# Kernel optimization log

Measured on AMD Instinct MI355X. Metric: run time of the kernel, lower is better.

The kernel has to match this reference:

```python
"""Hybrid diffusion / flow-matching backbone: DEPTH post-norm (DeepNorm) layers over latent tokens
x (BATCH, SEQ, D_MODEL) with an un-noised context prefix ctx (BATCH, CTX_LEN, D_MODEL) that passes
through the same layer weights. Conditioning c (BATCH, D_MODEL) for latents, learned c_ctx (D_MODEL,)
for context tokens, both through per-layer adaLN maps (shift, scale, gate for each sub-layer).
Even layers: bidirectional chunked gated DeltaNet heads + bidirectional chunkwise multi-scale
retention heads sharing one combined input projection and one output projection.
Odd layers: differential softmax attention with 2-D axial rotary positions on latent tokens.
Every layer ends with a gated ConvFFN (3x3 depthwise conv on the latent grid).
Context tokens read only context tokens; latent tokens read context + latent tokens.
Returns the latent stream (BATCH, SEQ, D_MODEL).
"""
import math
import jax, jax.numpy as jnp
from jax import lax
import numpy as np

D_MODEL = 1024
BATCH = 16
SEQ = 2048
DEPTH = 2

GRID_W = 64
CTX_LEN = 256

DN_HEADS = 4
DN_DK = 128
DN_DV = 128
DN_CONV = 3
DN_QKV = DN_HEADS * (2 * DN_DK + DN_DV)
RET_HEADS = 4
RET_DK = 128
RET_DV = 128
CHUNK = 64
EVEN_SIZES = (DN_QKV, DN_HEADS * DN_DV, 2 * DN_HEADS, 2 * DN_HEADS,
              RET_HEADS * RET_DK, RET_HEADS * RET_DK, RET_HEADS * RET_DV, RET_HEADS * RET_DV)
EVEN_IN = sum(EVEN_SIZES)
EVEN_MIX = DN_HEADS * DN_DV + RET_HEADS * RET_DV
DIFF_HEADS = 8
DIFF_HD = 64
DIFF_DV = 2 * DIFF_HD
ODD_IN = DIFF_HEADS * (4 * DIFF_HD + DIFF_DV)
ODD_MIX = DIFF_HEADS * DIFF_DV
Q_BLOCK = 128
D_FF = 2816
FFN_CONV = 3

ROPE_BASE = 10000.0
LN_EPS = 1e-5
NORM_EPS = 1e-6
DEEP_ALPHA = (2 * DEPTH) ** 0.25
DEEP_BETA = (8 * DEPTH) ** -0.25
N_EVEN = (DEPTH + 1) // 2
N_ODD = DEPTH // 2


def layer_norm(x, g, b):
    xf = x.astype(jnp.float32)
    mu = jnp.mean(xf, -1, keepdims=True)
    var = jnp.mean(jnp.square(xf - mu), -1, keepdims=True)
    y = (xf - mu) * lax.rsqrt(var + LN_EPS) * g.astype(jnp.float32) + b.astype(jnp.float32)
    return y.astype(x.dtype)


def rms_norm(x):
    xf = x.astype(jnp.float32)
    return xf * lax.rsqrt(jnp.mean(jnp.square(xf), -1, keepdims=True) + NORM_EPS)


def group_norm(x):
    xf = x.astype(jnp.float32)
    mu = jnp.mean(xf, -1, keepdims=True)
    var = jnp.mean(jnp.square(xf - mu), -1, keepdims=True)
    return (xf - mu) * lax.rsqrt(var + NORM_EPS)


def l2_normalize(x):
    xf = x.astype(jnp.float32)
    return xf * lax.rsqrt(jnp.sum(jnp.square(xf), -1, keepdims=True) + NORM_EPS)


def modulate(x, shift, scale):
    return x * (1 + scale) + shift


def to_heads(x, h):
    b, l, _ = x.shape
    return x.reshape(b, l, h, -1).transpose(0, 2, 1, 3)


def merge_heads(x):
    b, h, l, d = x.shape
    return x.transpose(0, 2, 1, 3).reshape(b, l, h * d)


def conv1d_centred(x, w):
    k = w.shape[0]
    p = k // 2
    l = x.shape[1]
    xp = jnp.pad(x, ((0, 0), (p, p), (0, 0)))
    out = xp[:, 0:l] * w[0]
    for i in range(1, k):
        out = out + xp[:, i:i + l] * w[i]
    return out


def dwconv2d_centred(x, w):
    k = w.shape[0]
    p = k // 2
    r, c = x.shape[1], x.shape[2]
    xp = jnp.pad(x, ((0, 0), (p, p), (p, p), (0, 0)))
    out = jnp.zeros_like(x)
    for i in range(k):
        for j in range(k):
            out = out + xp[:, i:i + r, j:j + c] * w[i, j]
    return out


def rope_1d(pos, dim):
    inv = ROPE_BASE ** (-jnp.arange(dim // 2, dtype=jnp.float32) / (dim // 2))
    return pos.astype(jnp.float32)[:, None] * inv[None]


def rope_2d(row, col, dim):
    n = dim // 4
    inv = ROPE_BASE ** (-jnp.arange(n, dtype=jnp.float32) / n)
    return jnp.concatenate([row.astype(jnp.float32)[:, None] * inv[None],
                            col.astype(jnp.float32)[:, None] * inv[None]], -1)


def apply_rotary(x, cos, sin):
    x1, x2 = jnp.split(x, 2, -1)
    return jnp.concatenate([x1 * cos - x2 * sin, x1 * sin + x2 * cos], -1)


def flip_seq(t):
    return jnp.flip(t, axis=2)


def gated_delta_chunked(q, k, v, log_a, beta, s0):
    """Gated delta rule S_t = a_t (I - b_t k_t k_t^T) S_{t-1} + b_t k_t v_t^T, o_t = S_t^T q_t,
    in chunked WY form. q,k (B,H,L,dk); v (B,H,L,dv); log_a, beta (B,H,L); s0 (B,H,dk,dv)."""
    f32 = jnp.float32
    q, k, v, log_a, beta = (t.astype(f32) for t in (q, k, v, log_a, beta))
    b, h, l, dk = q.shape
    dv = v.shape[-1]
    n = l // CHUNK
    q = q.reshape(b, h, n, CHUNK, dk)
    k = k.reshape(b, h, n, CHUNK, dk)
    v = v.reshape(b, h, n, CHUNK, dv)
    beta = beta.reshape(b, h, n, CHUNK)
    g = jnp.cumsum(log_a.reshape(b, h, n, CHUNK), -1)
    tri = jnp.tril(jnp.ones((CHUNK, CHUNK), bool))
    strict = jnp.tril(jnp.ones((CHUNK, CHUNK), bool), -1)
    dec_incl = jnp.exp(jnp.where(tri, g[..., :, None] - g[..., None, :], -jnp.inf))
    dec_strict = jnp.where(strict, dec_incl, 0.0)
    kb = k * beta[..., None]
    a_mat = jnp.einsum('bhnid,bhnjd->bhnij', kb, k) * dec_strict
    m_mat = a_mat + jnp.eye(CHUNK, dtype=f32)
    rhs = jnp.concatenate([v * beta[..., None], kb * jnp.exp(g)[..., None]], -1)
    sol = lax.linalg.triangular_solve(m_mat, rhs, left_side=True, lower=True, unit_diagonal=True)
    u_c, w_c = sol[..., :dv], sol[..., dv:]
    qk = jnp.einsum('bhnid,bhnjd->bhnij', q, k) * dec_incl
    q_g = q * jnp.exp(g)[..., None]
    k_g = k * jnp.exp(g[..., -1:] - g)[..., None]
    c_dec = jnp.exp(g[..., -1])
    xs = tuple(jnp.moveaxis(t, 2, 0) for t in (u_c, w_c, qk, q_g, k_g, c_dec))

    def step(s, inp):
        u_n, w_n, qk_n, qg_n, kg_n, cd_n = inp
        v_new = u_n - jnp.einsum('bhck,bhkv->bhcv', w_n, s)
        o = jnp.einsum('bhck,bhkv->bhcv', qg_n, s) + jnp.einsum('bhij,bhjv->bhiv', qk_n, v_new)
        s = cd_n[..., None, None] * s + jnp.einsum('bhck,bhcv->bhkv', kg_n, v_new)
        return s, o

    s, o = lax.scan(step, s0.astype(f32), xs)
    return jnp.moveaxis(o, 0, 2).reshape(b, h, l, dv), s


def retention_chunked(q, k, v, log_gamma, s0):
    """Retention o_n = sum_{m<=n} gamma^{n-m} (q_n.k_m) v_m in chunkwise-recurrent form.
    q,k (B,H,L,dk); v (B,H,L,dv); log_gamma (H,); s0 (B,H,dk,dv)."""
    f32 = jnp.float32
    q, k, v = (t.astype(f32) for t in (q, k, v))
    b, h, l, dk = q.shape
    dv = v.shape[-1]
    n = l // CHUNK
    q = q.reshape(b, h, n, CHUNK, dk)
    k = k.reshape(b, h, n, CHUNK, dk)
    v = v.reshape(b, h, n, CHUNK, dv)
    lg = log_gamma.astype(f32)[:, None]
    idx = jnp.arange(CHUNK, dtype=f32)
    rel = idx[:, None] - idx[None, :]
    dec = jnp.exp(jnp.where(rel >= 0, lg[:, :, None] * rel, -jnp.inf))
    o_in = jnp.einsum('bhnij,bhnjv->bhniv',
                      jnp.einsum('bhnid,bhnjd->bhnij', q, k) * dec[None, :, None], v)
    q_d = q * jnp.exp(lg * (idx + 1))[None, :, None, :, None]
    k_d = k * jnp.exp(lg * (CHUNK - 1 - idx))[None, :, None, :, None]
    c_dec = jnp.exp(lg[:, 0] * CHUNK)[None, :, None, None]
    xs = tuple(jnp.moveaxis(t, 2, 0) for t in (o_in, q_d, k_d, v))

    def step(s, inp):
        o_n, q_n, k_n, v_n = inp
        o = o_n + jnp.einsum('bhck,bhkv->bhcv', q_n, s)
        s = c_dec * s + jnp.einsum('bhck,bhcv->bhkv', k_n, v_n)
        return s, o

    s, o = lax.scan(step, s0.astype(f32), xs)
    return jnp.moveaxis(o, 0, 2).reshape(b, h, l, dv), s


def bidir_delta(q, k, v, log_a, beta, s_init):
    o_f, s_f = gated_delta_chunked(q, k, v, log_a[0], beta[0], s_init[0])
    o_b, s_b = gated_delta_chunked(flip_seq(q), flip_seq(k), flip_seq(v),
                                   flip_seq(log_a[1]), flip_seq(beta[1]), s_init[1])
    return o_f + flip_seq(o_b), (s_f, s_b)


def bidir_retention(q, k, v, log_gamma, s_init):
    o_f, s_f = retention_chunked(q, k, v, log_gamma[0], s_init[0])
    o_b, s_b = retention_chunked(flip_seq(q), flip_seq(k), flip_seq(v), log_gamma[1], s_init[1])
    return o_f + flip_seq(o_b), (s_f, s_b)


def even_mixer(h, hc, w_in, conv_w, a_log, dt_bias, norm_w, ret_decay, w_out, rot, need_ctx):
    """Gated DeltaNet heads + retention heads; one input projection, one output projection."""
    f32 = jnp.float32
    splits = np.cumsum(EVEN_SIZES)[:-1].tolist()

    def project(t, rot_t):
        bt, lt = t.shape[:2]
        qkv, z, a_raw, b_raw, rq, rk, rv, rg = jnp.split(t @ w_in, splits, -1)
        qkv = jax.nn.silu(conv1d_centred(qkv, conv_w))
        q, k, v = jnp.split(qkv, [DN_HEADS * DN_DK, 2 * DN_HEADS * DN_DK], -1)
        q = l2_normalize(to_heads(q, DN_HEADS)) * DN_DK ** -0.5
        k = l2_normalize(to_heads(k, DN_HEADS))
        v = to_heads(v, DN_HEADS)
        a_raw = a_raw.reshape(bt, lt, 2, DN_HEADS).transpose(2, 0, 3, 1).astype(f32)
        b_raw = b_raw.reshape(bt, lt, 2, DN_HEADS).transpose(2, 0, 3, 1).astype(f32)
        log_a = -jnp.exp(a_log.astype(f32))[:, None, :, None] * jax.nn.softplus(
            a_raw + dt_bias.astype(f32)[:, None, :, None])
        beta = jax.nn.sigmoid(b_raw)
        rq = rq.reshape(bt, lt, RET_HEADS, RET_DK)
        rk = rk.reshape(bt, lt, RET_HEADS, RET_DK)
        if rot_t is not None:
            rq = apply_rotary(rq, *rot_t)
            rk = apply_rotary(rk, *rot_t)
        rq = rq.transpose(0, 2, 1, 3)
        rk = rk.transpose(0, 2, 1, 3) * RET_DK ** -0.5
        rv = to_heads(rv, RET_HEADS)
        return (q, k, v, log_a, beta), (rq, rk, rv), z, rg

    def finish(o_dn, z, o_ret, g):
        dn = rms_norm(o_dn) * norm_w.astype(f32) * jax.nn.silu(to_heads(z, DN_HEADS).astype(f32))
        ret = merge_heads(group_norm(o_ret)) * jax.nn.silu(g.astype(f32))
        y = jnp.concatenate([merge_heads(dn), ret], -1)
        return y.astype(w_out.dtype) @ w_out

    log_gamma = -jnp.exp(ret_decay.astype(f32))
    dn_c, ret_c, z_c, g_c = project(hc, None)
    dn_l, ret_l, z_l, g_l = project(h, rot)
    bsz = h.shape[0]
    s0_dn = jnp.zeros((bsz, DN_HEADS, DN_DK, DN_DV), f32)
    s0_ret = jnp.zeros((bsz, RET_HEADS, RET_DK, RET_DV), f32)
    o_dn_c, st_dn = bidir_delta(*dn_c, (s0_dn, s0_dn))
    o_ret_c, st_ret = bidir_retention(*ret_c, log_gamma, (s0_ret, s0_ret))
    o_dn_l, _ = bidir_delta(*dn_l, st_dn)
    o_ret_l, _ = bidir_retention(*ret_l, log_gamma, st_ret)
    y = finish(o_dn_l, z_l, o_ret_l, g_l).astype(h.dtype)
    yc = finish(o_dn_c, z_c, o_ret_c, g_c).astype(h.dtype) if need_ctx else None
    return y, yc


def diff_mix(q, k, v, lam):
    """q (2,B,H,Lq,d), k (2,B,H,Lk,d), v (B,H,Lk,dv): (softmax(q1 k1) - lam softmax(q2 k2)) v."""
    s = jnp.einsum('cbhqd,cbhkd->cbhqk', q, k).astype(jnp.float32) * DIFF_HD ** -0.5
    p = jax.nn.softmax(s, -1)
    a = p[0] - lam * p[1]
    return jnp.einsum('bhqk,bhkd->bhqd', a.astype(v.dtype), v)


def odd_mixer(h, hc, w_qkv, lam_p, subln_w, w_out, rot, lambda_init, need_ctx):
    f32 = jnp.float32

    def project(t, rot_t):
        bt, lt = t.shape[:2]
        q, k, v = jnp.split(t @ w_qkv, [DIFF_HEADS * 2 * DIFF_HD, 2 * DIFF_HEADS * 2 * DIFF_HD], -1)
        q = q.reshape(bt, lt, DIFF_HEADS, 2, DIFF_HD)
        k = k.reshape(bt, lt, DIFF_HEADS, 2, DIFF_HD)
        if rot_t is not None:
            q = apply_rotary(q, *rot_t)
            k = apply_rotary(k, *rot_t)
        return q.transpose(3, 0, 2, 1, 4), k.transpose(3, 0, 2, 1, 4), to_heads(v, DIFF_HEADS)

    lp = lam_p.astype(f32)
    lam = jnp.exp(jnp.sum(lp[0] * lp[1])) - jnp.exp(jnp.sum(lp[2] * lp[3])) + lambda_init
    qc, kc, vc = project(hc, None)
    ql, kl, vl = project(h, rot)
    k_all = jnp.concatenate([kl, kc], axis=3)
    v_all = jnp.concatenate([vl, vc], axis=2)
    bsz, nh, l = ql.shape[1], ql.shape[2], ql.shape[3]
    nb = l // Q_BLOCK
    qb = ql.reshape(2, bsz, nh, nb, Q_BLOCK, DIFF_HD).transpose(3, 0, 1, 2, 4, 5)
    ob = lax.map(lambda qq: diff_mix(qq, k_all, v_all, lam), qb)
    o_l = ob.transpose(1, 2, 0, 3, 4).reshape(bsz, nh, l, DIFF_DV)

    def finish(o):
        o = rms_norm(o) * subln_w.astype(f32) * (1.0 - lambda_init)
        return (merge_heads(o).astype(w_out.dtype) @ w_out).astype(h.dtype)

    y = finish(o_l)
    yc = finish(diff_mix(qc, kc, vc, lam)) if need_ctx else None
    return y, yc


def conv_ffn(h, rows, w_gate, w_up, w_conv, w_down):
    """Gated MLP: down( silu(dwconv3x3(h W_gate)) * (h W_up) ); tokens laid out as (rows, L/rows)."""
    bt, lt, _ = h.shape
    a = h @ w_gate
    a = dwconv2d_centred(a.reshape(bt, rows, lt // rows, D_FF), w_conv).reshape(bt, lt, D_FF)
    return (jax.nn.silu(a) * (h @ w_up)) @ w_down


def setup_inputs(seed: int = 0) -> dict:
    key = jax.random.key(seed)
    ks = jax.random.split(key, 24)
    f32 = jnp.float32

    def nrm(k, shape, s):
        return jax.random.normal(k, shape, f32) * s

    x = nrm(ks[0], (BATCH, SEQ, D_MODEL), 1.0)
    c = nrm(ks[1], (BATCH, D_MODEL), 1.0)
    ctx = nrm(ks[2], (BATCH, CTX_LEN, D_MODEL), 1.0)
    c_ctx = nrm(ks[3], (D_MODEL,), 1.0)
    mod_w = nrm(ks[4], (DEPTH, D_MODEL, 6 * D_MODEL), 0.5 * D_MODEL ** -0.5)
    mod_b = nrm(ks[5], (DEPTH, 6 * D_MODEL), 0.02)
    ln_g = 1.0 + nrm(ks[6], (DEPTH, 2, D_MODEL), 0.02)
    ln_b = nrm(ks[7], (DEPTH, 2, D_MODEL), 0.02)
    e_w_in = nrm(ks[8], (N_EVEN, D_MODEL, EVEN_IN), D_MODEL ** -0.5)
    e_conv = nrm(ks[9], (N_EVEN, DN_CONV, DN_QKV), DN_CONV ** -0.5)
    e_a_log = jnp.log(jax.random.uniform(ks[10], (N_EVEN, 2, DN_HEADS), f32, 1.0, 16.0))
    dt = jnp.exp(jax.random.uniform(ks[11], (N_EVEN, 2, DN_HEADS), f32, math.log(1e-3), math.log(1e-1)))
    e_dt_bias = dt + jnp.log(-jnp.expm1(-dt))
    e_norm_w = 1.0 + nrm(ks[12], (N_EVEN, DN_DV), 0.02)
    base = jnp.log(-jnp.log1p(-jnp.power(2.0, -5.0 - jnp.arange(RET_HEADS, dtype=f32))))
    e_ret_decay = base + nrm(ks[13], (N_EVEN, 2, RET_HEADS), 0.05)
    e_w_out = nrm(ks[14], (N_EVEN, EVEN_MIX, D_MODEL), DEEP_BETA * EVEN_MIX ** -0.5)
    o_w_qkv = nrm(ks[15], (N_ODD, D_MODEL, ODD_IN), D_MODEL ** -0.5)
    o_lambda = nrm(ks[16], (N_ODD, 4, DIFF_HD), 0.1)
    o_subln_w = 1.0 + nrm(ks[17], (N_ODD, DIFF_DV), 0.02)
    o_w_out = nrm(ks[18], (N_ODD, ODD_MIX, D_MODEL), DEEP_BETA * ODD_MIX ** -0.5)
    f_w_gate = nrm(ks[19], (DEPTH, D_MODEL, D_FF), D_MODEL ** -0.5)
    f_w_up = nrm(ks[20], (DEPTH, D_MODEL, D_FF), D_MODEL ** -0.5)
    f_conv = nrm(ks[21], (DEPTH, FFN_CONV, FFN_CONV, D_FF), 1.0 / FFN_CONV)
    f_w_down = nrm(ks[22], (DEPTH, D_FF, D_MODEL), DEEP_BETA * D_FF ** -0.5)
    return {'x': x, 'c': c, 'ctx': ctx, 'c_ctx': c_ctx, 'mod_w': mod_w, 'mod_b': mod_b,
            'ln_g': ln_g, 'ln_b': ln_b, 'e_w_in': e_w_in, 'e_conv': e_conv, 'e_a_log': e_a_log,
            'e_dt_bias': e_dt_bias, 'e_norm_w': e_norm_w, 'e_ret_decay': e_ret_decay,
            'e_w_out': e_w_out, 'o_w_qkv': o_w_qkv, 'o_lambda': o_lambda, 'o_subln_w': o_subln_w,
            'o_w_out': o_w_out, 'f_w_gate': f_w_gate, 'f_w_up': f_w_up, 'f_conv': f_conv,
            'f_w_down': f_w_down}


def reference(x, c, ctx, c_ctx, mod_w, mod_b, ln_g, ln_b, e_w_in, e_conv, e_a_log, e_dt_bias,
              e_norm_w, e_ret_decay, e_w_out, o_w_qkv, o_lambda, o_subln_w, o_w_out,
              f_w_gate, f_w_up, f_conv, f_w_down):
    l = x.shape[1]
    rows = l // GRID_W
    pos = jnp.arange(l)
    ret_ang = rope_1d(pos, RET_DK)
    diff_ang = rope_2d(pos // GRID_W, pos % GRID_W, DIFF_HD)
    ret_rot = (jnp.cos(ret_ang)[None, :, None, :].astype(x.dtype),
               jnp.sin(ret_ang)[None, :, None, :].astype(x.dtype))
    diff_rot = (jnp.cos(diff_ang)[None, :, None, None, :].astype(x.dtype),
                jnp.sin(diff_ang)[None, :, None, None, :].astype(x.dtype))
    c_act = jax.nn.silu(c)
    cc_act = jax.nn.silu(c_ctx)
    for li in range(DEPTH):
        last = li == DEPTH - 1
        mod = (c_act @ mod_w[li] + mod_b[li])[:, None, :]
        modc = cc_act @ mod_w[li] + mod_b[li]
        sh_a, sc_a, g_a, sh_f, sc_f, g_f = jnp.split(mod, 6, -1)
        csh_a, csc_a, cg_a, csh_f, csc_f, cg_f = jnp.split(modc, 6, -1)
        h = modulate(x, sh_a, sc_a)
        hc = modulate(ctx, csh_a, csc_a)
        i = li // 2
        if li % 2 == 0:
            y, yc = even_mixer(h, hc, e_w_in[i], e_conv[i], e_a_log[i], e_dt_bias[i], e_norm_w[i],
                               e_ret_decay[i], e_w_out[i], ret_rot, not last)
        else:
            lambda_init = 0.8 - 0.6 * math.exp(-0.3 * li)
            y, yc = odd_mixer(h, hc, o_w_qkv[i], o_lambda[i], o_subln_w[i], o_w_out[i], diff_rot,
                              lambda_init, not last)
        x = layer_norm(DEEP_ALPHA * x + g_a * y, ln_g[li, 0], ln_b[li, 0])
        hf = modulate(x, sh_f, sc_f)
        x = layer_norm(DEEP_ALPHA * x + g_f * conv_ffn(hf, rows, f_w_gate[li], f_w_up[li], f_conv[li], f_w_down[li]),
                       ln_g[li, 1], ln_b[li, 1])
        if not last:
            ctx = layer_norm(DEEP_ALPHA * ctx + cg_a * yc, ln_g[li, 0], ln_b[li, 0])
            hcf = modulate(ctx, csh_f, csc_f)
            ctx = layer_norm(DEEP_ALPHA * ctx + cg_f * conv_ffn(hcf, 1, f_w_gate[li], f_w_up[li], f_conv[li], f_w_down[li]),
                             ln_g[li, 1], ln_b[li, 1])
    return x
```

## Files before the change

### kernel.hip

```cpp
#include <hip/hip_runtime.h>
#include <hip/hip_cooperative_groups.h>
#include <cstdio>
#include <cstdint>
namespace cg = cooperative_groups;

#define LAS __attribute__((address_space(3)))
typedef unsigned short bf16_t;
typedef short bf16x8 __attribute__((ext_vector_type(8)));
typedef short s16x4 __attribute__((ext_vector_type(4)));
typedef float f32x4 __attribute__((ext_vector_type(4)));
typedef float f32x2 __attribute__((ext_vector_type(2)));
typedef float f32x16 __attribute__((ext_vector_type(16)));
typedef unsigned u32x4 __attribute__((ext_vector_type(4)));
typedef unsigned u32x2 __attribute__((ext_vector_type(2)));
typedef __bf16 bf16x2_t __attribute__((ext_vector_type(2)));

constexpr int D = 1024, NB = 16, SEQL = 2048, CTXL = 256;
constexpr int ML = NB * SEQL, MC = NB * CTXL, MT = ML + MC;
constexpr int DFF = 2816;
constexpr int NWAVES = 8, NTHREADS = 512;
constexpr float LN_EPS = 1e-5f, NORM_EPS = 1e-6f;
constexpr float DEEP_ALPHA = 1.41421356237309515f;
constexpr float LAMBDA_INIT1 = 0.8f - 0.6f * 0.74081822068171788f;
constexpr float ATT_C2 = 0.125f * 1.4426950408889634f;

constexpr size_t MiB = 1u << 20;
constexpr size_t WS_CTL = 0;
constexpr size_t WS_MOD = 128 * 1024;
constexpr size_t WS_RETCS = 1 * MiB;
constexpr size_t WS_DIFFCS = 2 * MiB;
constexpr size_t WS_XRC = 3 * MiB;
constexpr size_t WS_WGU = 19 * MiB;
constexpr size_t WS_WD = 30 * MiB;
constexpr size_t WS_H = 35 * MiB + 512 * 1024;
constexpr size_t WS_BIG = 107 * MiB + 512 * 1024;
constexpr size_t WS_WIN = WS_BIG;
constexpr size_t WS_WOUT0 = WS_BIG + 8 * MiB + 512 * 1024;
constexpr size_t WS_QKVR = 118 * MiB;
constexpr size_t WS_Z = 226 * MiB;
constexpr size_t WS_RQ = 262 * MiB, WS_RK = 298 * MiB, WS_RV = 334 * MiB, WS_RG = 370 * MiB;
constexpr size_t WS_AB = 406 * MiB;
constexpr size_t WS_O3 = 409 * MiB;
constexpr size_t WS_G = WS_BIG;
constexpr size_t WS_U = WS_BIG + 198 * MiB;
constexpr size_t WS_Q1 = WS_BIG, WS_K1 = WS_BIG + 72 * MiB, WS_VT = WS_BIG + 144 * MiB, WS_Y1 = WS_BIG + 216 * MiB;
constexpr size_t WS_WQK1 = 400 * MiB, WS_WV1 = 404 * MiB, WS_WO1 = 406 * MiB;
constexpr size_t WS_END = WS_U + 198 * MiB;
static_assert(WS_END <= 512 * MiB, "ws map");
constexpr int LDS_BYTES = 147456;

__device__ __forceinline__ unsigned cvtpk(float lo, float hi) { f32x2 v = {lo, hi}; bf16x2_t b = __builtin_convertvector(v, bf16x2_t); return __builtin_bit_cast(unsigned, b); }
__device__ __forceinline__ bf16_t f2bf(float f) { return (bf16_t)(cvtpk(f, 0.f) & 0xffffu); }
__device__ __forceinline__ float bf2f(unsigned short b) { return __uint_as_float(((unsigned)b) << 16); }
__device__ __forceinline__ float bflo(unsigned w) { return __uint_as_float(w << 16); }
__device__ __forceinline__ float bfhi(unsigned w) { return __uint_as_float(w & 0xffff0000u); }
__device__ __forceinline__ float silu_f(float x) { return x / (1.f + __expf(-x)); }
__device__ __forceinline__ float sigmoid_f(float x) { return 1.f / (1.f + __expf(-x)); }
__device__ __forceinline__ float wave_sum(float v) {
#pragma unroll
    for (int o = 1; o < 64; o <<= 1) v += __shfl_xor(v, o);
    return v;
}
__device__ __forceinline__ int crow(int r, int hi) { return (r & 3) + 8 * (r >> 2) + 4 * hi; }

namespace pg8 {
constexpr int BM = 256, BK = 64, HALF = 128, HTB = HALF * BK * 2, STAGE_BYTES = 8 * HTB, NXCD = 8, WGM = 8;
__host__ __device__ __forceinline__ int lds_byte(int r, int c) { const int st = (r >> 4) * 2 + (c >> 5), rr = r & 15, cc = c & 31, ob = rr * 64 + cc * 2; return st * 1024 + (ob ^ (((ob >> 9) & 1) << 5)); }
__host__ __device__ __forceinline__ void stage_rc(int b, int& R, int& C) { const int st = b / 1024, sb = b % 1024, swz = sb ^ (((sb >> 9) & 1) << 5); R = (st >> 1) * 16 + swz / 64; C = (st & 1) * 32 + (swz % 64) / 2; }
__host__ __device__ __forceinline__ int perm32(int rho) { const int n = rho >> 4, i = rho & 15; return 8 * (i >> 2) + 4 * n + (i & 3); }

struct Unit { int pm, pn, g; };
struct GemmDesc { const bf16_t* A; const bf16_t* Bt; int nM, nN; };

struct Order {
    const bf16_t *A0, *B0, *A1, *B1; int nM0, nN0, nM1, nN1; int K, G, c; int nwg0, nwg1;
    __device__ void init(int K_, int G_, int c_, GemmDesc g0) { K = K_; G = G_; c = c_; A0 = g0.A; B0 = g0.Bt; nM0 = g0.nM; nN0 = g0.nN; A1 = g0.A; B1 = g0.Bt; nM1 = 1; nN1 = 1; nwg0 = g0.nM * g0.nN; nwg1 = 0; }
    __device__ void init2(int K_, int G_, int c_, GemmDesc g0, GemmDesc g1) { K = K_; G = G_; c = c_; A0 = g0.A; B0 = g0.Bt; nM0 = g0.nM; nN0 = g0.nN; A1 = g1.A; B1 = g1.Bt; nM1 = g1.nM; nN1 = g1.nN; nwg0 = nM0 * nN0; nwg1 = nM1 * nN1; }
    __device__ bool next(int i, Unit& u) const {
        long L = (long)i * G + c; if (L >= nwg0 + nwg1) return false;
        int gi = 0, nwg = nwg0; if (L >= nwg0) { gi = 1; L -= nwg0; nwg = nwg1; }
        const int nM = gi ? nM1 : nM0, nN = gi ? nN1 : nN0;
        int wgid = (int)L; { const int q = nwg / NXCD, r = nwg % NXCD, xcd = wgid % NXCD, off = wgid / NXCD; wgid = (xcd < r ? xcd * (q + 1) : r * (q + 1) + (xcd - r) * q) + off; }
        const int nig = WGM * nN, gid = wgid / nig, fm = gid * WGM, gsz = (nM - fm) < WGM ? (nM - fm) : WGM;
        u.pm = fm + ((wgid % nig) % gsz); u.pn = (wgid % nig) / gsz; u.g = gi; return true;
    }
    __device__ __forceinline__ const char* abase(const Unit& u) const { return (const char*)(u.g ? A1 : A0) + (size_t)u.pm * (size_t)(BM * 2) * K; }
    __device__ __forceinline__ const char* bbase(const Unit& u) const { return (const char*)(u.g ? B1 : B0) + (size_t)u.pn * (size_t)(BM * 2) * K; }
};

template <class Epi, bool SP2 = true>
__device__ __forceinline__ void gemm_phase(LAS unsigned char* lds, const Order& S, const Epi& E) {
    const int tid = threadIdx.x, wid = __builtin_amdgcn_readfirstlane(tid >> 6), lane = tid & 63, wr = wid >> 2, wc = wid & 3, fr = lane & 15, fq = lane >> 4;
    const int K = S.K, nt = K / BK;
    unsigned voffA[2], voffB[2];
#pragma unroll
    for (int i = 0; i < 2; ++i) { int R, C; stage_rc(tid * 16 + i * 8192, R, C); const int Rb = Epi::PERM ? ((R & ~31) + perm32(R & 31)) : R;
        voffA[i] = (unsigned)(R * K + C) * 2u; voffB[i] = (unsigned)(Rb * K + C) * 2u; }
    const size_t kstep = (size_t)(BK * 2);
    const size_t hstep = (size_t)HALF * K * 2;
    const unsigned ldsw = (unsigned)wid * 1024u;
    const int aoff = lds_byte(wr * 64 + fr, fq * 8), boff = lds_byte(wc * 32 + fr, fq * 8);
#define PG8_SA(b, h) (((b) * 2 + (h)) * HTB)
#define PG8_SB(b, h) ((4 + (b) * 2 + (h)) * HTB)
#define PG8_STAGE(bufoff, gbase, voff) do { _Pragma("unroll") for (int _i = 0; _i < 2; ++_i) \
        __builtin_amdgcn_global_load_lds((const unsigned*)((const char*)(gbase) + (voff)[_i]), (LAS unsigned*)(lds + (bufoff) + ldsw + _i * 8192), 16, 0, 0); } while (0)
#define PG8_LDA(dst, b, h) do { _Pragma("unroll") for (int m = 0; m < 4; ++m) _Pragma("unroll") for (int k = 0; k < 2; ++k) dst[m][k] = *(const LAS bf16x8*)(lds + PG8_SA(b, h) + aoff + m * 2048 + k * 1024); } while (0)
#define PG8_LDB(dst, b, h) do { _Pragma("unroll") for (int n = 0; n < 2; ++n) _Pragma("unroll") for (int k = 0; k < 2; ++k) dst[n][k] = *(const LAS bf16x8*)(lds + PG8_SB(b, h) + boff + n * 2048 + k * 1024); } while (0)
#define PG8_MMA(ai, bj, At, Bt) do { __builtin_amdgcn_s_setprio(1); _Pragma("unroll") for (int m = 0; m < 4; ++m) _Pragma("unroll") for (int n = 0; n < 2; ++n) _Pragma("unroll") for (int k = 0; k < 2; ++k) \
        acc[ai][bj][m][n] = __builtin_amdgcn_mfma_f32_16x16x32_bf16(Bt[n][k], At[m][k], acc[ai][bj][m][n], 0, 0, 0); __builtin_amdgcn_s_setprio(0); } while (0)
#define PG8_WAIT_V(n) asm volatile("s_waitcnt vmcnt(" #n ")" ::: "memory")
#define PG8_WAIT_L(n) asm volatile("s_waitcnt lgkmcnt(" #n ")" ::: "memory")
#define PG8_BAR __builtin_amdgcn_s_barrier()
#define PG8_SCHED __builtin_amdgcn_sched_barrier(0)
    Unit cur, nxt; int ui = 0;
    if (!S.next(0, cur)) return;
    f32x4 acc[2][2][4][2];
#pragma unroll
    for (int a = 0; a < 2; ++a)
#pragma unroll
        for (int b = 0; b < 2; ++b)
#pragma unroll
            for (int m = 0; m < 4; ++m)
#pragma unroll
                for (int n = 0; n < 2; ++n) acc[a][b][m][n] = (f32x4){0.f, 0.f, 0.f, 0.f};
    bf16x8 At[4][2], B0[2][2], B1[2][2];
    const char* cA = S.abase(cur); const char* cB = S.bbase(cur);
    if constexpr (SP2) {
        PG8_STAGE(PG8_SB(0, 0), cB, voffB); PG8_STAGE(PG8_SB(0, 1), cB + hstep, voffB); PG8_STAGE(PG8_SA(0, 0), cA, voffA); PG8_STAGE(PG8_SA(0, 1), cA + hstep, voffA);
        if (wr == 1) PG8_BAR;
        PG8_WAIT_V(2); PG8_BAR;
        PG8_STAGE(PG8_SB(1, 0), cB + kstep, voffB); PG8_STAGE(PG8_SA(1, 0), cA + kstep, voffA); PG8_STAGE(PG8_SB(1, 1), cB + hstep + kstep, voffB);
        PG8_WAIT_V(6); PG8_BAR;
    } else {
        PG8_STAGE(PG8_SB(0, 0), cB, voffB); PG8_STAGE(PG8_SA(0, 0), cA, voffA); PG8_STAGE(PG8_SB(0, 1), cB + hstep, voffB); PG8_STAGE(PG8_SA(0, 1), cA + hstep, voffA);
        if (wr == 1) PG8_BAR;
        PG8_WAIT_V(4); PG8_BAR;
        PG8_STAGE(PG8_SB(1, 0), cB + kstep, voffB); PG8_STAGE(PG8_SA(1, 0), cA + kstep, voffA); PG8_STAGE(PG8_SB(1, 1), cB + hstep + kstep, voffB);
        PG8_WAIT_V(6); PG8_BAR;
    }
    for (;;) {
        const bool has_next = S.next(ui + 1, nxt);
        const char* nA = has_next ? S.abase(nxt) : cA; const char* nB = has_next ? S.bbase(nxt) : cB;
        for (int t = 0; t < nt; t += 2) {
            const bool last = (t == nt - 2);
            const char* a1 = cA + (size_t)(t + 1) * kstep;
            const char* a2 = last ? nA : cA + (size_t)(t + 2) * kstep; const char* b2 = last ? nB : cB + (size_t)(t + 2) * kstep;
            const char* a3 = a2 + kstep; const char* b3 = b2 + kstep;
            if constexpr (SP2) {
            PG8_LDB(B0, 0, 0); PG8_LDB(B1, 0, 1); PG8_SCHED; PG8_LDA(At, 0, 0); PG8_STAGE(PG8_SA(1, 1), a1 + hstep, voffA);
            PG8_WAIT_V(8); PG8_WAIT_L(0); PG8_BAR; PG8_MMA(0, 0, At, B0); PG8_MMA(0, 1, At, B1); PG8_BAR; PG8_SCHED;
            PG8_LDA(At, 0, 1); PG8_STAGE(PG8_SB(0, 0), b2, voffB); PG8_STAGE(PG8_SB(0, 1), b2 + hstep, voffB); PG8_STAGE(PG8_SA(0, 0), a2, voffA);
            PG8_WAIT_V(8); PG8_WAIT_L(0); PG8_BAR; PG8_MMA(1, 0, At, B0); PG8_MMA(1, 1, At, B1); PG8_BAR; PG8_SCHED;
            PG8_LDB(B0, 1, 0); PG8_LDB(B1, 1, 1); PG8_SCHED; PG8_LDA(At, 1, 0); PG8_STAGE(PG8_SA(0, 1), a2 + hstep, voffA);
            PG8_WAIT_V(8); PG8_WAIT_L(0); PG8_BAR; PG8_MMA(0, 0, At, B0); PG8_MMA(0, 1, At, B1); PG8_BAR; PG8_SCHED;
            PG8_LDA(At, 1, 1); PG8_STAGE(PG8_SB(1, 0), b3, voffB); PG8_STAGE(PG8_SB(1, 1), b3 + hstep, voffB); PG8_STAGE(PG8_SA(1, 0), a3, voffA);
            PG8_WAIT_V(8); PG8_WAIT_L(0); PG8_BAR; PG8_MMA(1, 0, At, B0); PG8_MMA(1, 1, At, B1); PG8_BAR; PG8_SCHED;
            } else {
            PG8_LDB(B0, 0, 0); PG8_SCHED; PG8_LDA(At, 0, 0); PG8_STAGE(PG8_SA(1, 1), a1 + hstep, voffA);
            PG8_WAIT_L(8); PG8_BAR; PG8_WAIT_L(0); PG8_MMA(0, 0, At, B0); PG8_BAR; PG8_SCHED;
            PG8_LDB(B1, 0, 1); PG8_STAGE(PG8_SB(0, 0), b2, voffB);
            PG8_BAR; PG8_WAIT_L(0); PG8_MMA(0, 1, At, B1); PG8_BAR;
            PG8_LDA(At, 0, 1); PG8_STAGE(PG8_SA(0, 0), a2, voffA);
            PG8_BAR; PG8_WAIT_L(0); PG8_MMA(1, 0, At, B0); PG8_BAR; PG8_SCHED;
            PG8_STAGE(PG8_SB(0, 1), b2 + hstep, voffB);
            PG8_WAIT_V(6); PG8_BAR; PG8_MMA(1, 1, At, B1); PG8_BAR;
            PG8_LDB(B0, 1, 0); PG8_SCHED; PG8_LDA(At, 1, 0); PG8_STAGE(PG8_SA(0, 1), a2 + hstep, voffA);
            PG8_WAIT_L(8); PG8_BAR; PG8_WAIT_L(0); PG8_MMA(0, 0, At, B0); PG8_BAR; PG8_SCHED;
            PG8_LDB(B1, 1, 1); PG8_STAGE(PG8_SB(1, 0), b3, voffB);
            PG8_BAR; PG8_WAIT_L(0); PG8_MMA(0, 1, At, B1); PG8_BAR;
            PG8_LDA(At, 1, 1); PG8_STAGE(PG8_SA(1, 0), a3, voffA);
            PG8_BAR; PG8_WAIT_L(0); PG8_MMA(1, 0, At, B0); PG8_BAR; PG8_SCHED;
            PG8_STAGE(PG8_SB(1, 1), b3 + hstep, voffB);
            PG8_WAIT_V(6); PG8_BAR; PG8_MMA(1, 1, At, B1); PG8_BAR;
            }
        }
        if (wr == 0) PG8_BAR;
        E(acc, cur, wr, wc, fr, fq);
        if (!has_next) break;
#pragma unroll
        for (int a = 0; a < 2; ++a)
#pragma unroll
            for (int b = 0; b < 2; ++b)
#pragma unroll
                for (int m = 0; m < 4; ++m)
#pragma unroll
                    for (int n = 0; n < 2; ++n) acc[a][b][m][n] = (f32x4){0.f, 0.f, 0.f, 0.f};
        cur = nxt; cA = nA; cB = nB; ++ui;
        if (wr == 1) PG8_BAR;
    }
    PG8_WAIT_V(0);
    PG8_BAR;
#undef PG8_SA
#undef PG8_SB
#undef PG8_STAGE
#undef PG8_LDA
#undef PG8_LDB
#undef PG8_MMA
#undef PG8_WAIT_V
#undef PG8_WAIT_L
#undef PG8_BAR
#undef PG8_SCHED
}
}
namespace epi {
using pg8::Unit; using pg8::BM; using pg8::HALF;
__device__ __forceinline__ void rot8(f32x4& v0, f32x4& v1, const f32x4 a, const f32x4 b) {
    float x, y;
    x = v0[0]; y = v0[1]; v0[0] = x * a[0] - y * a[1]; v0[1] = x * a[1] + y * a[0];
    x = v0[2]; y = v0[3]; v0[2] = x * a[2] - y * a[3]; v0[3] = x * a[3] + y * a[2];
    x = v1[0]; y = v1[1]; v1[0] = x * b[0] - y * b[1]; v1[1] = x * b[1] + y * b[0];
    x = v1[2]; y = v1[3]; v1[2] = x * b[2] - y * b[3]; v1[3] = x * b[3] + y * b[2];
}
__device__ __forceinline__ u32x4 pack8(const f32x4 v0, const f32x4 v1) { u32x4 w; w.x = cvtpk(v0[0], v0[1]); w.y = cvtpk(v0[2], v0[3]); w.z = cvtpk(v1[0], v1[1]); w.w = cvtpk(v1[2], v1[3]); return w; }

struct EpiIn {
    static constexpr bool PERM = true;
    bf16_t *QKVR, *Z, *RQ, *RK, *RV, *RG; const float* retcs;
    __device__ __forceinline__ void operator()(const f32x4 (&acc)[2][2][4][2], const Unit& u, int wr, int wc, int fr, int fq) const {
        bf16_t* base; int ldc, colt; bool rot = false; float sc = 1.f;
        if (u.pn < 6) { base = QKVR; ldc = 1536; colt = u.pn * 256; }
        else { const int t = (u.pn - 6) >> 1; colt = ((u.pn - 6) & 1) * 256; ldc = 512; base = t == 0 ? Z : t == 1 ? RQ : t == 2 ? RK : t == 3 ? RV : RG;
               rot = (t == 1 || t == 2) && (u.pm < ML / 256); if (t == 2) sc = 0.088388347648318447f; }
        const int row0 = u.pm * BM + wr * 64 + fr, col0 = colt + wc * 32 + 8 * fq;
#pragma unroll
        for (int ai = 0; ai < 2; ++ai)
#pragma unroll
            for (int m = 0; m < 4; ++m) { const int row = row0 + ai * HALF + m * 16; const int pos = row & (SEQL - 1);
#pragma unroll
                for (int bj = 0; bj < 2; ++bj) { f32x4 v0 = acc[ai][bj][m][0], v1 = acc[ai][bj][m][1]; const int c = col0 + bj * HALF;
                    if (rot) { const f32x4* cs = (const f32x4*)(retcs + ((size_t)pos * 64 + ((c & 127) >> 1)) * 2); rot8(v0, v1, cs[0], cs[1]); }
                    v0 = v0 * sc; v1 = v1 * sc;
                    *(u32x4*)(base + (size_t)row * ldc + c) = pack8(v0, v1); } }
    }
};
struct EpiQKV1 {
    static constexpr bool PERM = true;
    bf16_t *Q1, *K1, *VT; const float* diffcs;
    __device__ __forceinline__ void operator()(const f32x4 (&acc)[2][2][4][2], const Unit& u, int wr, int wc, int fr, int fq) const {
        if (u.g == 1) {
            const int row0 = u.pm * BM + wr * 64 + fr, col0 = u.pn * BM + wc * 32 + 8 * fq;
#pragma unroll
            for (int ai = 0; ai < 2; ++ai)
#pragma unroll
                for (int m = 0; m < 4; ++m) { const int row = row0 + ai * HALF + m * 16;
#pragma unroll
                    for (int bj = 0; bj < 2; ++bj) *(u32x4*)(VT + (size_t)row * MT + col0 + bj * HALF) = pack8(acc[ai][bj][m][0], acc[ai][bj][m][1]); }
            return;
        }
        bf16_t* base = (u.pn < 4) ? Q1 : K1; const int colt = (u.pn & 3) * 256; const float sc = (u.pn < 4) ? ATT_C2 : 1.f; const bool rot = u.pm < ML / 256;
        const int row0 = u.pm * BM + wr * 64 + fr, col0 = colt + wc * 32 + 8 * fq;
#pragma unroll
        for (int ai = 0; ai < 2; ++ai)
#pragma unroll
            for (int m = 0; m < 4; ++m) { const int row = row0 + ai * HALF + m * 16; const int pos = row & (SEQL - 1);
#pragma unroll
                for (int bj = 0; bj < 2; ++bj) { f32x4 v0 = acc[ai][bj][m][0], v1 = acc[ai][bj][m][1]; const int c = col0 + bj * HALF;
                    if (rot) { const f32x4* cs = (const f32x4*)(diffcs + ((size_t)pos * 32 + ((c & 63) >> 1)) * 2); rot8(v0, v1, cs[0], cs[1]); }
                    v0 = v0 * sc; v1 = v1 * sc;
                    *(u32x4*)(base + (size_t)row * 1024 + c) = pack8(v0, v1); } }
    }
};
struct EpiGU {
    static constexpr bool PERM = true;
    bf16_t *G, *U;
    __device__ __forceinline__ void operator()(const f32x4 (&acc)[2][2][4][2], const Unit& u, int wr, int wc, int fr, int fq) const {
        bf16_t* base = (u.pn < 11) ? G : U; const int colt = (u.pn < 11 ? u.pn : u.pn - 11) * 256;
        const int row0 = u.pm * BM + wr * 64 + fr, col0 = colt + wc * 32 + 8 * fq;
#pragma unroll
        for (int ai = 0; ai < 2; ++ai)
#pragma unroll
            for (int m = 0; m < 4; ++m) { const int row = row0 + ai * HALF + m * 16;
#pragma unroll
                for (int bj = 0; bj < 2; ++bj) *(u32x4*)(base + (size_t)row * DFF + col0 + bj * HALF) = pack8(acc[ai][bj][m][0], acc[ai][bj][m][1]); }
    }
};
struct EpiRes {
    static constexpr bool PERM = false;
    const float *xinL, *xinC; float *outL, *outC; const float* gate;
    __device__ __forceinline__ void operator()(const f32x4 (&acc)[2][2][4][2], const Unit& u, int wr, int wc, int fr, int fq) const {
        const bool lat = u.pm < ML / 256; const int mr = lat ? (u.pm >> 3) : 16;
        const float* xin = lat ? xinL : xinC - (size_t)ML * D; float* out = lat ? outL : outC - (size_t)ML * D;
        const float* gp = gate + (size_t)mr * 6144;
        const int col0 = u.pn * BM + wc * 32 + 4 * fq;
#pragma unroll
        for (int bj = 0; bj < 2; ++bj)
#pragma unroll
            for (int n = 0; n < 2; ++n) { const int c = col0 + bj * HALF + n * 16; const f32x4 gv = *(const f32x4*)(gp + c);
#pragma unroll
                for (int ai = 0; ai < 2; ++ai)
#pragma unroll
                    for (int m = 0; m < 4; ++m) { const size_t off = (size_t)(u.pm * BM + ai * HALF + wr * 64 + m * 16 + fr) * D + c;
                        const f32x4 xv = *(const f32x4*)(xin + off); *(f32x4*)(out + off) = xv * DEEP_ALPHA + gv * acc[ai][bj][m][n]; } }
    }
};
}
struct Args {
    const float* in[23];
    float* out; unsigned char* ws;
};
struct Ctx {
    LAS unsigned char* lds; int tid, lane, wave, G, vcu, bid;
    const Args* a;
};
#define IN_X 0
#define IN_C 1
#define IN_CTX 2
#define IN_CCTX 3
#define IN_MODW 4
#define IN_MODB 5
#define IN_LNG 6
#define IN_LNB 7
#define IN_EWIN 8
#define IN_ECONV 9
#define IN_EALOG 10
#define IN_EDTB 11
#define IN_ENORMW 12
#define IN_ERETD 13
#define IN_EWOUT 14
#define IN_OWQKV 15
#define IN_OLAM 16
#define IN_OSUBLN 17
#define IN_OWOUT 18
#define IN_FWG 19
#define IN_FWU 20
#define IN_FCONV 21
#define IN_FWD 22

template <class Map>
__device__ __forceinline__ void transpose_item(const float* W, int ldw, int K, bf16_t* WT, LAS float* scr, int item, int nblk, int lane, Map map) {
    const int kb = item / nblk, nb = item % nblk, k0 = 64 * kb, n0 = 32 * nb;
    const int sc = map(n0 + (lane & 31));
#pragma unroll 8
    for (int i = 0; i < 32; ++i) { const int kk = 2 * i + (lane >> 5); scr[kk * 33 + (lane & 31)] = sc >= 0 ? W[(size_t)(k0 + kk) * ldw + sc] : 0.f; }
    asm volatile("s_waitcnt lgkmcnt(0)" ::: "memory");
    const int c = lane & 7;
#pragma unroll
    for (int j = 0; j < 4; ++j) { const int n = (lane >> 3) + 8 * j; const LAS float* s = scr + (8 * c) * 33 + n;
        u32x4 o; o.x = cvtpk(s[0 * 33], s[1 * 33]); o.y = cvtpk(s[2 * 33], s[3 * 33]); o.z = cvtpk(s[4 * 33], s[5 * 33]); o.w = cvtpk(s[6 * 33], s[7 * 33]);
        *(u32x4*)(WT + (size_t)(n0 + n) * K + k0 + 8 * c) = o; }
    asm volatile("s_waitcnt lgkmcnt(0)" ::: "memory");
}
struct MapId { int off; __device__ int operator()(int n) const { return n + off; } };
struct MapWin {
    __device__ int operator()(int n) const {
        if (n < 2048) return n;
        if (n < 3072) { const int t = (n - 2048) >> 9, e = (n - 2048) & 511, hh = e >> 7, w = e & 127, p = w >> 1, s = w & 1; return (t == 0 ? 2064 : 2576) + hh * 128 + p + 64 * s; }
        if (n < 3584) return 3088 + (n - 3072);
        return 3600 + (n - 3584);
    }
};
struct MapQK1 {
    __device__ int operator()(int n) const { const int blk = n >> 6, e = n & 63, p = e >> 1, s = e & 1; return blk * 64 + p + 32 * s; }
};
struct MapGU { __device__ int operator()(int n) const { return n; } };

__device__ __forceinline__ void p0_weights_l0(const Ctx& C) {
    LAS float* scr = (LAS float*)(C.lds + C.wave * 16384);
    const int gw = C.vcu * NWAVES + C.wave, NGW = C.G * NWAVES;
    const Args& A = *C.a; unsigned char* ws = A.ws;
    constexpr int I_IN = 16 * 128, I_OUT = 16 * 32, I_G = 16 * 88, I_D = 44 * 32;
    for (int it = gw; it < I_IN + I_OUT + 2 * I_G + I_D; it += NGW) {
        int r = it;
        if (r < I_IN) { transpose_item(A.in[IN_EWIN], 4112, 1024, (bf16_t*)(ws + WS_WIN), scr, r, 128, C.lane, MapWin{}); continue; } r -= I_IN;
        if (r < I_OUT) { transpose_item(A.in[IN_EWOUT], 1024, 1024, (bf16_t*)(ws + WS_WOUT0), scr, r, 32, C.lane, MapId{0}); continue; } r -= I_OUT;
        if (r < I_G) { transpose_item(A.in[IN_FWG], DFF, 1024, (bf16_t*)(ws + WS_WGU), scr, r, 88, C.lane, MapId{0}); continue; } r -= I_G;
        if (r < I_G) { transpose_item(A.in[IN_FWU], DFF, 1024, (bf16_t*)(ws + WS_WGU) + (size_t)DFF * 1024, scr, r, 88, C.lane, MapId{0}); continue; } r -= I_G;
        transpose_item(A.in[IN_FWD], 1024, DFF, (bf16_t*)(ws + WS_WD), scr, r, 32, C.lane, MapId{0});
    }
}
__device__ __forceinline__ void p_weights_l1(const Ctx& C) {
    LAS float* scr = (LAS float*)(C.lds + C.wave * 16384);
    const int gw = C.vcu * NWAVES + C.wave, NGW = C.G * NWAVES;
    const Args& A = *C.a; unsigned char* ws = A.ws;
    constexpr int I_QK = 16 * 64, I_V = 16 * 32, I_O = 16 * 32, I_G = 16 * 88, I_D = 44 * 32;
    const float* fg = A.in[IN_FWG] + (size_t)1024 * DFF; const float* fu = A.in[IN_FWU] + (size_t)1024 * DFF; const float* fd = A.in[IN_FWD] + (size_t)DFF * 1024;
    for (int it = gw; it < I_QK + I_V + I_O + 2 * I_G + I_D; it += NGW) {
        int r = it;
        if (r < I_QK) { transpose_item(A.in[IN_OWQKV], 3072, 1024, (bf16_t*)(ws + WS_WQK1), scr, r, 64, C.lane, MapQK1{}); continue; } r -= I_QK;
        if (r < I_V) { transpose_item(A.in[IN_OWQKV], 3072, 1024, (bf16_t*)(ws + WS_WV1), scr, r, 32, C.lane, MapId{2048}); continue; } r -= I_V;
        if (r < I_O) { transpose_item(A.in[IN_OWOUT], 1024, 1024, (bf16_t*)(ws + WS_WO1), scr, r, 32, C.lane, MapId{0}); continue; } r -= I_O;
        if (r < I_G) { transpose_item(fg, DFF, 1024, (bf16_t*)(ws + WS_WGU), scr, r, 88, C.lane, MapId{0}); continue; } r -= I_G;
        if (r < I_G) { transpose_item(fu, DFF, 1024, (bf16_t*)(ws + WS_WGU) + (size_t)DFF * 1024, scr, r, 88, C.lane, MapId{0}); continue; } r -= I_G;
        transpose_item(fd, 1024, DFF, (bf16_t*)(ws + WS_WD), scr, r, 32, C.lane, MapId{0});
    }
}
__device__ __forceinline__ void p0_mod(const Ctx& C) {
    const Args& A = *C.a; float* MOD = (float*)(A.ws + WS_MOD);
    LAS float* act = (LAS float*)(C.lds + 65536) + C.wave * (17 * 128);
    LAS float* red = (LAS float*)(C.lds);
    for (int task = C.bid; task < 2 * 96; task += C.G) {
        const int l = task / 96, cg_ = task % 96, col = cg_ * 64 + C.lane, k0 = C.wave * 128;
        for (int e = C.lane; e < 17 * 128; e += 64) { const int r = e >> 7, k = e & 127; const float v = r < 16 ? A.in[IN_C][r * 1024 + k0 + k] : A.in[IN_CCTX][k0 + k]; act[e] = silu_f(v); }
        asm volatile("s_waitcnt lgkmcnt(0)" ::: "memory");
        float acc[17];
#pragma unroll
        for (int r = 0; r < 17; ++r) acc[r] = 0.f;
        const float* wp = A.in[IN_MODW] + ((size_t)l * 1024 + k0) * 6144 + col;
#pragma unroll 4
        for (int k = 0; k < 128; ++k) { const float w = wp[(size_t)k * 6144];
#pragma unroll
            for (int r = 0; r < 17; ++r) acc[r] += act[r * 128 + k] * w; }
#pragma unroll
        for (int r = 0; r < 17; ++r) red[(C.wave * 17 + r) * 64 + C.lane] = acc[r];
        __syncthreads();
        for (int e = C.tid; e < 17 * 64; e += NTHREADS) { const int r = e >> 6, cc = e & 63; float s = 0.f;
#pragma unroll
            for (int w = 0; w < 8; ++w) s += red[(w * 17 + r) * 64 + cc];
            MOD[((size_t)l * 17 + r) * 6144 + cg_ * 64 + cc] = s + A.in[IN_MODB][l * 6144 + cg_ * 64 + cc]; }
        __syncthreads();
    }
}
__device__ __forceinline__ void sincos_rev(float ang, float& c, float& s) {
    const double rev = (double)ang * 0.15915494309189533577; const float fr = (float)(rev - floor(rev));
    s = __builtin_amdgcn_sinf(fr); c = __builtin_amdgcn_cosf(fr);
}
__device__ __forceinline__ void p0_tables(const Ctx& C) {
    const Args& A = *C.a; float* rcs = (float*)(A.ws + WS_RETCS); float* dcs = (float*)(A.ws + WS_DIFFCS);
    const int gt = C.bid * NTHREADS + C.tid, NT = C.G * NTHREADS;
    for (int e = gt; e < 2048 * 64; e += NT) { const int pos = e >> 6, p = e & 63; const float inv = exp2f(-(float)p * (13.287712379549449f / 64.f)); float c, s; sincos_rev((float)pos * inv, c, s); rcs[2 * e] = c; rcs[2 * e + 1] = s; }
    for (int e = gt; e < 2048 * 32; e += NT) { const int pos = e >> 5, p = e & 31; const float inv = exp2f(-(float)(p & 15) * (13.287712379549449f / 16.f));
        const float pp = (float)(p < 16 ? (pos >> 6) : (pos & 63)); float c, s; sincos_rev(pp * inv, c, s); dcs[2 * e] = c; dcs[2 * e + 1] = s; }
    if (gt == 0) { const float* lp = A.in[IN_OLAM]; float s01 = 0.f, s23 = 0.f; for (int i = 0; i < 64; ++i) { s01 += lp[i] * lp[64 + i]; s23 += lp[128 + i] * lp[192 + i]; }
        ((float*)(A.ws + WS_CTL))[0] = __expf(s01) - __expf(s23) + LAMBDA_INIT1; }
}

__device__ __forceinline__ void p1_modulate_ab(const Ctx& C) {
    const Args& A = *C.a; const float* MOD = (const float*)(A.ws + WS_MOD); bf16_t* H = (bf16_t*)(A.ws + WS_H); float* AB = (float*)(A.ws + WS_AB);
    LAS float* wab = (LAS float*)C.lds;
    for (int e = C.tid; e < 16 * 1024; e += NTHREADS) { const int k = e >> 4, j = e & 15; wab[j * 1024 + k] = A.in[IN_EWIN][(size_t)k * 4112 + 2048 + j]; }
    __syncthreads();
    const int gw = C.vcu * NWAVES + C.wave, NGW = C.G * NWAVES;
    for (int row = gw; row < MT; row += NGW) {
        const bool lat = row < ML; const float* xr = lat ? A.in[IN_X] + (size_t)row * D : A.in[IN_CTX] + (size_t)(row - ML) * D;
        const float* mp = MOD + (size_t)(lat ? (row >> 11) : 16) * 6144;
        f32x4 hv[4];
#pragma unroll
        for (int j = 0; j < 4; ++j) { const int c = 4 * C.lane + 256 * j; const f32x4 xv = *(const f32x4*)(xr + c), sh = *(const f32x4*)(mp + c), sc = *(const f32x4*)(mp + 1024 + c);
            hv[j] = xv * (sc + 1.f) + sh; u32x2 w; w.x = cvtpk(hv[j][0], hv[j][1]); w.y = cvtpk(hv[j][2], hv[j][3]); *(u32x2*)(H + (size_t)row * D + c) = w; }
        float mine = 0.f;
#pragma unroll 2
        for (int q = 0; q < 16; ++q) { float s = 0.f;
#pragma unroll
            for (int j = 0; j < 4; ++j) { const f32x4 w = *(const LAS f32x4*)(wab + q * 1024 + 4 * C.lane + 256 * j); s += hv[j][0] * w[0] + hv[j][1] * w[1] + hv[j][2] * w[2] + hv[j][3] * w[3]; }
            s = wave_sum(s); mine = (C.lane == q) ? s : mine; }
        if (C.lane < 16) AB[(size_t)row * 16 + C.lane] = mine;
    }
    __syncthreads();
}
__device__ __forceinline__ void p_ln(const Ctx& C, int nrows, const float* lng, const float* lnb, const float* modbase  , int shoff, int scoff, bool want_h) {
    const Args& A = *C.a; bf16_t* H = (bf16_t*)(A.ws + WS_H);
    const int gw = C.vcu * NWAVES + C.wave, NGW = C.G * NWAVES;
    f32x4 gv[4], bv[4];
#pragma unroll
    for (int j = 0; j < 4; ++j) { const int c = 4 * C.lane + 256 * j; gv[j] = *(const f32x4*)(lng + c); bv[j] = *(const f32x4*)(lnb + c); }
    for (int row = gw; row < nrows; row += NGW) {
        const bool lat = row < ML; float* xr = lat ? A.out + (size_t)row * D : (float*)(A.ws + WS_XRC) + (size_t)(row - ML) * D;
        f32x4 v[4]; float s = 0.f;
#pragma unroll
        for (int j = 0; j < 4; ++j) { v[j] = *(const f32x4*)(xr + 4 * C.lane + 256 * j); s += (v[j][0] + v[j][1]) + (v[j][2] + v[j][3]); }
        const float mean = wave_sum(s) * (1.f / D); float s2 = 0.f;
#pragma unroll
        for (int j = 0; j < 4; ++j) { v[j] = v[j] - mean; s2 += (v[j][0] * v[j][0] + v[j][1] * v[j][1]) + (v[j][2] * v[j][2] + v[j][3] * v[j][3]); }
        const float rstd = rsqrtf(wave_sum(s2) * (1.f / D) + LN_EPS);
        const float* mp = modbase ? modbase + (size_t)(lat ? (row >> 11) : 16) * 6144 : nullptr;
#pragma unroll
        for (int j = 0; j < 4; ++j) { const int c = 4 * C.lane + 256 * j; const f32x4 y = v[j] * rstd * gv[j] + bv[j]; *(f32x4*)(xr + c) = y;
            if (want_h) { const f32x4 sh = *(const f32x4*)(mp + shoff + c), sc = *(const f32x4*)(mp + scoff + c); const f32x4 h = y * (sc + 1.f) + sh;
                u32x2 w; w.x = cvtpk(h[0], h[1]); w.y = cvtpk(h[2], h[3]); *(u32x2*)(H + (size_t)row * D + c) = w; } }
    }
}
__device__ __forceinline__ void p5_finish(const Ctx& C) {
    const Args& A = *C.a; bf16_t* Y = (bf16_t*)(A.ws + WS_H);
    const bf16_t* O0 = (const bf16_t*)A.out; const bf16_t* O1 = O0 + (size_t)MT * 512; const bf16_t* O2 = O1 + (size_t)MT * 512; const bf16_t* O3 = (const bf16_t*)(A.ws + WS_O3);
    const bf16_t* Z = (const bf16_t*)(A.ws + WS_Z); const bf16_t* RG = (const bf16_t*)(A.ws + WS_RG);
    const int gw = C.vcu * NWAVES + C.wave, NGW = C.G * NWAVES;
    const int kind = C.lane >> 5, c0 = (C.lane & 31) * 16;
    float nw[16];
#pragma unroll
    for (int e = 0; e < 16; ++e) nw[e] = A.in[IN_ENORMW][(c0 & 127) + e];
    for (int row = gw; row < MT; row += NGW) {
        const bf16_t* pa = (kind ? O2 : O0) + (size_t)row * 512 + c0; const bf16_t* pb = (kind ? O3 : O1) + (size_t)row * 512 + c0; const bf16_t* pg = (kind ? RG : Z) + (size_t)row * 512 + c0;
        float o[16], gt[16];
#pragma unroll
        for (int q = 0; q < 2; ++q) { const u32x4 a = *(const u32x4*)(pa + 8 * q), b = *(const u32x4*)(pb + 8 * q), g = *(const u32x4*)(pg + 8 * q);
#pragma unroll
            for (int e = 0; e < 4; ++e) { o[8 * q + 2 * e] = bflo(a[e]) + bflo(b[e]); o[8 * q + 2 * e + 1] = bfhi(a[e]) + bfhi(b[e]); gt[8 * q + 2 * e] = bflo(g[e]); gt[8 * q + 2 * e + 1] = bfhi(g[e]); } }
        float s = 0.f, ss = 0.f;
#pragma unroll
        for (int e = 0; e < 16; ++e) { s += o[e]; }
        s += __shfl_xor(s, 1); s += __shfl_xor(s, 2); s += __shfl_xor(s, 4);
        const float mu = kind ? s * (1.f / 128.f) : 0.f;
#pragma unroll
        for (int e = 0; e < 16; ++e) { o[e] -= mu; ss += o[e] * o[e]; }
        ss += __shfl_xor(ss, 1); ss += __shfl_xor(ss, 2); ss += __shfl_xor(ss, 4);
        const float rn = rsqrtf(ss * (1.f / 128.f) + NORM_EPS);
        u32x4 w[2];
#pragma unroll
        for (int q = 0; q < 2; ++q)
#pragma unroll
            for (int e = 0; e < 4; ++e) { const int i0 = 8 * q + 2 * e; const float y0 = o[i0] * rn * (kind ? 1.f : nw[i0]) * silu_f(gt[i0]), y1 = o[i0 + 1] * rn * (kind ? 1.f : nw[i0 + 1]) * silu_f(gt[i0 + 1]); w[q][e] = cvtpk(y0, y1); }
        bf16_t* yp = Y + (size_t)row * D + kind * 512 + c0;
        *(u32x4*)(yp) = w[0]; *(u32x4*)(yp + 8) = w[1];
    }
}
__device__ __forceinline__ f32x4 ld4bf(const bf16_t* p) { const u32x2 w = *(const u32x2*)p; return (f32x4){bflo(w.x), bfhi(w.x), bflo(w.y), bfhi(w.y)}; }
__device__ __forceinline__ void p_conv(const Ctx& C, int li, bool with_ctx) {
    const Args& A = *C.a; const bf16_t* G = (const bf16_t*)(A.ws + WS_G); bf16_t* U = (bf16_t*)(A.ws + WS_U);
    const float* cw = A.in[IN_FCONV] + (size_t)li * 9 * DFF;
    const int gw = C.vcu * NWAVES + C.wave, NGW = C.G * NWAVES;
    const int ntask = (NB * 32 + (with_ctx ? NB * 4 : 0)) * 11;
    for (int task = gw; task < ntask; task += NGW) {
        const int cb = task % 11, st = task / 11; const int ch0 = cb * 256 + C.lane * 4;
        int tok0, W, c_start; bool up, dn;
        if (st < NB * 32) { const int b = st >> 5, rr = st & 31; tok0 = b * SEQL + rr * 64; W = 64; c_start = 0; up = rr > 0; dn = rr < 31; }
        else { const int s2 = st - NB * 32, b = s2 >> 2, sg = s2 & 3; tok0 = ML + b * CTXL + sg * 64; W = 256; c_start = sg * 64; up = false; dn = false; }
        f32x4 w[9];
#pragma unroll
        for (int q = 0; q < 9; ++q) w[q] = *(const f32x4*)(cw + q * DFF + ch0);
        const f32x4 zero = {0.f, 0.f, 0.f, 0.f};
        const bf16_t* gp = G + (size_t)tok0 * DFF + ch0;
        f32x4 P[3], Cc[3], N[3];
#define LDCOL(dst, cc) do { const int c_ = (cc); const bool ok_ = (c_start + c_) >= 0 && (c_start + c_) < W; const bf16_t* q_ = gp + (ptrdiff_t)c_ * DFF; \
        dst[0] = (ok_ && up) ? ld4bf(q_ - (ptrdiff_t)64 * DFF) : zero; dst[1] = ok_ ? ld4bf(q_) : zero; dst[2] = (ok_ && dn) ? ld4bf(q_ + (ptrdiff_t)64 * DFF) : zero; } while (0)
        LDCOL(P, -1); LDCOL(Cc, 0); LDCOL(N, 1);
        for (int cc = 0; cc < 64; ++cc) {
            f32x4 NN[3]; LDCOL(NN, cc + 2);
            bf16_t* up_ = U + (size_t)(tok0 + cc) * DFF + ch0; const f32x4 uv = ld4bf(up_);
            f32x4 a = zero;
#pragma unroll
            for (int di = 0; di < 3; ++di) a += w[di * 3 + 0] * P[di] + w[di * 3 + 1] * Cc[di] + w[di * 3 + 2] * N[di];
            u32x2 o; o.x = cvtpk(silu_f(a[0]) * uv[0], silu_f(a[1]) * uv[1]); o.y = cvtpk(silu_f(a[2]) * uv[2], silu_f(a[3]) * uv[3]); *(u32x2*)up_ = o;
#pragma unroll
            for (int di = 0; di < 3; ++di) { P[di] = Cc[di]; Cc[di] = N[di]; N[di] = NN[di]; }
        }
#undef LDCOL
    }
}
namespace scan {
constexpr int LDK = 136, LDC = 72;
constexpr int S_ST = 0, S_K = 34816, S_Q = 52224, S_ACOL = 69632, S_QKM = 86016, S_TM = 95232, S_KBG = 104448, S_VB = 122880, S_CW = 141312, S_GS = 145920, S_BS = 146176;
constexpr int R_QD = 69632, R_KDT = 87040, R_VT = 105472, R_PM = 123904;
static_assert(S_BS + 256 <= LDS_BYTES && R_PM + 9216 <= LDS_BYTES, "scan LDS map");
#define MFMA32(a, b, c) __builtin_amdgcn_mfma_f32_32x32x16_bf16((a), (b), (c), 0, 0, 0)
template <int KS>
__device__ __forceinline__ void mm(f32x16& acc, const LAS bf16_t* A, int lda, const LAS bf16_t* Bt, int ldb, int lane) {
    const LAS bf16_t* pa = A + (lane & 31) * lda + 8 * (lane >> 5); const LAS bf16_t* pb = Bt + (lane & 31) * ldb + 8 * (lane >> 5);
#pragma unroll
    for (int ks = 0; ks < KS; ++ks) { const bf16x8 a = *(const LAS bf16x8*)(pa + 16 * ks); const bf16x8 b = *(const LAS bf16x8*)(pb + 16 * ks); acc = MFMA32(a, b, acc); }
}
__device__ __forceinline__ f32x16 zero16() { f32x16 z;
#pragma unroll
    for (int i = 0; i < 16; ++i) z[i] = 0.f; return z; }
__device__ __forceinline__ void unpack16(const u32x4 a, const u32x4 b, float (&f)[16]) {
#pragma unroll
    for (int e = 0; e < 4; ++e) { f[2 * e] = bflo(a[e]); f[2 * e + 1] = bfhi(a[e]); f[8 + 2 * e] = bflo(b[e]); f[8 + 2 * e + 1] = bfhi(b[e]); }
}
__device__ __forceinline__ void st16(LAS bf16_t* p, const float (&f)[16], float s) {
    u32x4 a, b;
#pragma unroll
    for (int e = 0; e < 4; ++e) { a[e] = cvtpk(f[2 * e] * s, f[2 * e + 1] * s); b[e] = cvtpk(f[8 + 2 * e] * s, f[8 + 2 * e + 1] * s); }
    *(LAS u32x4*)p = a; *(LAS u32x4*)(p + 8) = b;
}
__device__ __forceinline__ void conv16(float (&y)[16], const bf16_t* p, bool okm, bool okp, const LAS float* cw) {
    const u32x4 z = {0u, 0u, 0u, 0u};
    const u32x4 c0 = *(const u32x4*)p, c1 = *(const u32x4*)(p + 8);
    const u32x4 m0 = okm ? *(const u32x4*)(p - 1536) : z, m1 = okm ? *(const u32x4*)(p - 1536 + 8) : z;
    const u32x4 p0 = okp ? *(const u32x4*)(p + 1536) : z, p1 = okp ? *(const u32x4*)(p + 1536 + 8) : z;
    float xm[16], xc[16], xp[16]; unpack16(m0, m1, xm); unpack16(c0, c1, xc); unpack16(p0, p1, xp);
#pragma unroll
    for (int e = 0; e < 16; ++e) { const float a = xm[e] * cw[e] + xc[e] * cw[384 + e] + xp[e] * cw[768 + e]; y[e] = silu_f(a); }
}
__device__ __forceinline__ float dppA0(float v) { return __builtin_bit_cast(float, __builtin_amdgcn_mov_dpp(__builtin_bit_cast(int, v), 0xA0, 0xF, 0xF, true)); }
__device__ __forceinline__ float dppF5(float v) { return __builtin_bit_cast(float, __builtin_amdgcn_mov_dpp(__builtin_bit_cast(int, v), 0xF5, 0xF, 0xF, true)); }

__device__ __forceinline__ void dn_chain(const Ctx& C, int b, int h, int dir) {
    const Args& A = *C.a;
#define DN_PTRS(lds) LAS bf16_t* St = (LAS bf16_t*)((lds) + S_ST); LAS bf16_t* Kt = (LAS bf16_t*)((lds) + S_K); LAS bf16_t* Qt = (LAS bf16_t*)((lds) + S_Q); \
    LAS float* Acol = (LAS float*)((lds) + S_ACOL); LAS bf16_t* QKm = (LAS bf16_t*)((lds) + S_QKM); LAS bf16_t* Tm = (LAS bf16_t*)((lds) + S_TM); \
    LAS bf16_t* KBG = (LAS bf16_t*)((lds) + S_KBG); LAS bf16_t* VB = (LAS bf16_t*)((lds) + S_VB); LAS float* CW = (LAS float*)((lds) + S_CW); \
    LAS float* GS = (LAS float*)((lds) + S_GS); LAS float* BS = (LAS float*)((lds) + S_BS);
    const bf16_t* QKVR = (const bf16_t*)(A.ws + WS_QKVR); const float* AB = (const float*)(A.ws + WS_AB);
    bf16_t* OUT = (bf16_t*)A.out + (size_t)dir * MT * 512;
    const int tid0 = C.tid, wid = C.wave, lane0 = C.lane;
    { DN_PTRS(C.lds) const int tid = tid0;
    for (int e = tid; e < 1152; e += NTHREADS) { const int tap = e / 384, rem = e % 384, seg = rem >> 7, ee = rem & 127; CW[e] = A.in[IN_ECONV][tap * 1536 + seg * 512 + h * 128 + ee]; }
    for (int e = tid; e < 8704; e += NTHREADS) ((LAS unsigned*)St)[e] = 0u; (void)Kt; (void)Qt; (void)Acol; (void)QKm; (void)Tm; (void)KBG; (void)VB; (void)GS; (void)BS; }
    f32x16 accS[2]; accS[0] = zero16(); accS[1] = zero16();
    const float Aexp = __expf(A.in[IN_EALOG][dir * 4 + h]), dtb = A.in[IN_EDTB][dir * 4 + h];
    const int mt = wid >> 2, nt = wid & 3;
    __syncthreads();
    for (int n = 0; n < 36; ++n) {
        int zoff = 0; asm volatile("" : "+s"(zoff));
        LAS unsigned char* lds = C.lds + zoff; DN_PTRS(lds)
        const int tid = tid0 + zoff, lane = lane0 + zoff, r = lane & 31, hh = lane >> 5, ti = tid >> 3, tj = tid & 7;
        int seq0, Lseq, cidx;
        if (n < 4) { cidx = dir ? 3 - n : n; seq0 = ML + b * CTXL; Lseq = CTXL; } else { const int m_ = n - 4; cidx = dir ? 31 - m_ : m_; seq0 = b * SEQL; Lseq = SEQL; }
        const int base = seq0 + cidx * 64;
        if (wid == 0) {
            const int row = base + (dir ? 63 - lane : lane);
            const float av = AB[(size_t)row * 16 + dir * 4 + h] + dtb, bv = AB[(size_t)row * 16 + 8 + dir * 4 + h];
            const float sp = av > 20.f ? av : log1pf(__expf(av));
            float la = -Aexp * sp;
#pragma unroll
            for (int d = 1; d < 64; d <<= 1) { const float t = __shfl_up(la, d); if (lane >= d) la += t; }
            GS[lane] = la; BS[lane] = sigmoid_f(bv);
        }
        float q[16], k[16], v[16];
        {
            const int tokrow = base + (dir ? 63 - ti : ti); const bool okm = tokrow - 1 >= seq0, okp = tokrow + 1 < seq0 + Lseq;
            const bf16_t* p = QKVR + (size_t)tokrow * 1536 + h * 128 + tj * 16;
            conv16(q, p, okm, okp, CW + tj * 16); asm volatile("" ::: "memory"); conv16(k, p + 512, okm, okp, CW + 128 + tj * 16); asm volatile("" ::: "memory"); conv16(v, p + 1024, okm, okp, CW + 256 + tj * 16);
            float sq = 0.f, sk = 0.f;
#pragma unroll
            for (int e = 0; e < 16; ++e) { sq += q[e] * q[e]; sk += k[e] * k[e]; }
            sq += __shfl_xor(sq, 1); sq += __shfl_xor(sq, 2); sq += __shfl_xor(sq, 4);
            sk += __shfl_xor(sk, 1); sk += __shfl_xor(sk, 2); sk += __shfl_xor(sk, 4);
            const float rq = rsqrtf(sq + NORM_EPS) * 0.088388347648318447f, rk = rsqrtf(sk + NORM_EPS);
#pragma unroll
            for (int e = 0; e < 16; ++e) { q[e] *= rq; k[e] *= rk; }
        }
        __syncthreads();
        const float g_i = GS[ti], beta_i = BS[ti], g_last = GS[63]; const float eg = __expf(g_i);
        st16(Kt + ti * LDK + tj * 16, k, 1.f); st16(Qt + ti * LDK + tj * 16, q, 1.f);
        { const float sb = beta_i * eg;
#pragma unroll
          for (int e = 0; e < 16; ++e) { KBG[(tj * 16 + e) * LDC + ti] = f2bf(k[e] * sb); VB[(tj * 16 + e) * LDC + ti] = f2bf(v[e] * beta_i); } }
        __syncthreads();
        {
            const int w4 = wid & 3, cm = w4 >> 1, cn = w4 & 1;
            if (!(cm == 0 && cn == 1)) {
                f32x16 acc = zero16();
                mm<8>(acc, (wid < 4 ? Kt : Qt) + 32 * cm * LDK, LDK, Kt + 32 * cn * LDK, LDK, lane);
                const int jj = 32 * cn + r; const float gj = GS[jj];
#pragma unroll
                for (int reg = 0; reg < 16; ++reg) { const int ii = 32 * cm + crow(reg, hh); const float dec = __expf(fminf(GS[ii] - gj, 0.f));
                    if (wid < 4) { if (ii > jj) Acol[jj * 64 + (ii & 1) * 32 + (ii >> 1)] = BS[ii] * acc[reg] * dec; }
                    else QKm[ii * LDC + jj] = f2bf(ii >= jj ? acc[reg] * dec : 0.f); }
            } else if (wid >= 4) {
#pragma unroll
                for (int reg = 0; reg < 16; ++reg) QKm[crow(reg, hh) * LDC + 32 + r] = 0;
            }
        }
        __syncthreads();
        st16(Qt + ti * LDK + tj * 16, q, eg);
#ifndef NO_TSOLVE
        if (wid < 2) {
            const int col = tid >> 1, p = tid & 1; const LAS float* ap = Acol + p * 32;
            float x[32];
#pragma unroll
            for (int ii = 0; ii < 32; ++ii) x[ii] = (2 * ii + p == col) ? 1.f : 0.f;
#pragma unroll
            for (int j = 0; j < 63; ++j) {
                const float xv = x[j >> 1]; const float xj = (j & 1) ? dppF5(xv) : dppA0(xv);
                if ((j & 1) == 0) { const float a0 = ap[j * 64 + (j >> 1)]; x[j >> 1] -= (p == 1) ? a0 * xj : 0.f; }
#pragma unroll
                for (int ii = (j >> 1) + 1; ii < 32; ++ii) x[ii] -= ap[j * 64 + ii] * xj;
                asm volatile("" ::: "memory");
            }
#pragma unroll
            for (int ii = 0; ii < 32; ++ii) Tm[(2 * ii + p) * LDC + col] = f2bf(x[ii]);
        }
#endif
        __syncthreads();
        f32x16 uacc = zero16();
        {
            mm<4>(uacc, Tm + 32 * mt * LDC, LDC, VB + 32 * nt * LDC, LDC, lane);
            f32x16 wacc = zero16(); mm<4>(wacc, Tm + 32 * mt * LDC, LDC, KBG + 32 * nt * LDC, LDC, lane);
#pragma unroll
            for (int reg = 0; reg < 16; ++reg) Kt[(32 * mt + crow(reg, hh)) * LDK + 32 * nt + r] = f2bf(-wacc[reg]);
        }
        __syncthreads();
        {
            mm<8>(uacc, Kt + 32 * mt * LDK, LDK, St + 32 * nt * LDK, LDK, lane);
#pragma unroll
            for (int q4 = 0; q4 < 4; ++q4) { u32x2 w; w.x = cvtpk(uacc[4 * q4], uacc[4 * q4 + 1]); w.y = cvtpk(uacc[4 * q4 + 2], uacc[4 * q4 + 3]);
                *(LAS u32x2*)(KBG + (32 * nt + r) * LDC + 32 * mt + 8 * q4 + 4 * hh) = w; }
            const float ek = __expf(g_last - g_i);
#pragma unroll
            for (int e = 0; e < 16; ++e) VB[(tj * 16 + e) * LDC + ti] = f2bf(k[e] * ek);
        }
        const float cd = __expf(g_last);
        __syncthreads();
        {
            f32x16 oacc = zero16();
            mm<8>(oacc, Qt + 32 * mt * LDK, LDK, St + 32 * nt * LDK, LDK, lane);
            mm<4>(oacc, QKm + 32 * mt * LDC, LDC, KBG + 32 * nt * LDC, LDC, lane);
#pragma unroll
            for (int reg = 0; reg < 16; ++reg) { const int ii = 32 * mt + crow(reg, hh); const int row = base + (dir ? 63 - ii : ii);
                OUT[(size_t)row * 512 + h * 128 + 32 * nt + r] = f2bf(oacc[reg]); }
#pragma unroll
            for (int t = 0; t < 2; ++t) { const int kt = mt * 2 + t; accS[t] = accS[t] * cd; mm<4>(accS[t], VB + 32 * kt * LDC, LDC, KBG + 32 * nt * LDC, LDC, lane); }
        }
        __syncthreads();
#pragma unroll
        for (int t = 0; t < 2; ++t) { const int kt = mt * 2 + t;
#pragma unroll
            for (int q4 = 0; q4 < 4; ++q4) { u32x2 w; w.x = cvtpk(accS[t][4 * q4], accS[t][4 * q4 + 1]); w.y = cvtpk(accS[t][4 * q4 + 2], accS[t][4 * q4 + 3]);
                *(LAS u32x2*)(St + (32 * nt + r) * LDK + 32 * kt + 8 * q4 + 4 * hh) = w; } }
    }
    __syncthreads();
}

__device__ __forceinline__ void ret_chain(const Ctx& C, int b, int h, int dir) {
    const Args& A = *C.a;
#define RET_PTRS(lds) LAS bf16_t* St = (LAS bf16_t*)((lds) + S_ST); LAS bf16_t* Kt = (LAS bf16_t*)((lds) + S_K); LAS bf16_t* Qt = (LAS bf16_t*)((lds) + S_Q); \
    LAS bf16_t* QD = (LAS bf16_t*)((lds) + R_QD); LAS bf16_t* KDt = (LAS bf16_t*)((lds) + R_KDT); LAS bf16_t* Vt = (LAS bf16_t*)((lds) + R_VT); LAS bf16_t* Pm = (LAS bf16_t*)((lds) + R_PM);
    const bf16_t* RQ = (const bf16_t*)(A.ws + WS_RQ); const bf16_t* RK = (const bf16_t*)(A.ws + WS_RK); const bf16_t* RV = (const bf16_t*)(A.ws + WS_RV);
    bf16_t* OUT = dir == 0 ? (bf16_t*)A.out + (size_t)2 * MT * 512 : (bf16_t*)(A.ws + WS_O3);
    const int tid0 = C.tid, wid = C.wave, lane0 = C.lane;
    for (int e = tid0; e < 8704; e += NTHREADS) ((LAS unsigned*)(C.lds + S_ST))[e] = 0u;
    f32x16 accS[2]; accS[0] = zero16(); accS[1] = zero16();
    const float lg = -__expf(A.in[IN_ERETD][dir * 4 + h]);
    const float cdec = __expf(lg * 64.f), eqi = __expf(lg * (float)((tid0 >> 3) + 1)), eki = __expf(lg * (float)(63 - (tid0 >> 3)));
    const int mt = wid >> 2, nt = wid & 3;
    __syncthreads();
    for (int n = 0; n < 36; ++n) {
        int zoff = 0; asm volatile("" : "+s"(zoff));
        LAS unsigned char* lds = C.lds + zoff; RET_PTRS(lds)
        const int tid = tid0 + zoff, lane = lane0 + zoff, r = lane & 31, hh = lane >> 5, ti = tid >> 3, tj = tid & 7;
        int seq0, cidx;
        if (n < 4) { cidx = dir ? 3 - n : n; seq0 = ML + b * CTXL; } else { const int m_ = n - 4; cidx = dir ? 31 - m_ : m_; seq0 = b * SEQL; }
        const int base = seq0 + cidx * 64;
        {
            const int tokrow = base + (dir ? 63 - ti : ti); const size_t off = (size_t)tokrow * 512 + h * 128 + tj * 16;
            float q[16], k[16], v[16];
            unpack16(*(const u32x4*)(RQ + off), *(const u32x4*)(RQ + off + 8), q); unpack16(*(const u32x4*)(RK + off), *(const u32x4*)(RK + off + 8), k); unpack16(*(const u32x4*)(RV + off), *(const u32x4*)(RV + off + 8), v);
            st16(Qt + ti * LDK + tj * 16, q, 1.f); st16(Kt + ti * LDK + tj * 16, k, 1.f); st16(QD + ti * LDK + tj * 16, q, eqi);
#pragma unroll
            for (int e = 0; e < 16; ++e) { KDt[(tj * 16 + e) * LDC + ti] = f2bf(k[e] * eki); Vt[(tj * 16 + e) * LDC + ti] = f2bf(v[e]); }
        }
        __syncthreads();
        if (wid < 4) {
            const int cm = wid >> 1, cn = wid & 1;
            if (!(cm == 0 && cn == 1)) {
                f32x16 acc = zero16(); mm<8>(acc, Qt + 32 * cm * LDK, LDK, Kt + 32 * cn * LDK, LDK, lane);
                const int jj = 32 * cn + r;
#pragma unroll
                for (int reg = 0; reg < 16; ++reg) { const int ii = 32 * cm + crow(reg, hh); Pm[ii * LDC + jj] = f2bf(ii >= jj ? acc[reg] * __expf(lg * (float)(ii - jj)) : 0.f); }
            } else {
#pragma unroll
                for (int reg = 0; reg < 16; ++reg) Pm[crow(reg, hh) * LDC + 32 + r] = 0;
            }
        }
        __syncthreads();
        {
            f32x16 oacc = zero16();
            mm<4>(oacc, Pm + 32 * mt * LDC, LDC, Vt + 32 * nt * LDC, LDC, lane);
            mm<8>(oacc, QD + 32 * mt * LDK, LDK, St + 32 * nt * LDK, LDK, lane);
#pragma unroll
            for (int reg = 0; reg < 16; ++reg) { const int ii = 32 * mt + crow(reg, hh); const int row = base + (dir ? 63 - ii : ii);
                OUT[(size_t)row * 512 + h * 128 + 32 * nt + r] = f2bf(oacc[reg]); }
#pragma unroll
            for (int t = 0; t < 2; ++t) { const int kt = mt * 2 + t; accS[t] = accS[t] * cdec; mm<4>(accS[t], KDt + 32 * kt * LDC, LDC, Vt + 32 * nt * LDC, LDC, lane); }
        }
        __syncthreads();
#pragma unroll
        for (int t = 0; t < 2; ++t) { const int kt = mt * 2 + t;
#pragma unroll
            for (int q4 = 0; q4 < 4; ++q4) { u32x2 w; w.x = cvtpk(accS[t][4 * q4], accS[t][4 * q4 + 1]); w.y = cvtpk(accS[t][4 * q4 + 2], accS[t][4 * q4 + 3]);
                *(LAS u32x2*)(St + (32 * nt + r) * LDK + 32 * kt + 8 * q4 + 4 * hh) = w; } }
    }
    __syncthreads();
}
__device__ __forceinline__ void p_scan(const Ctx& C) {
    for (int ch = C.bid; ch < 256; ch += C.G) {
        const int kind = ch >> 7, rest = ch & 127, b = rest >> 3, h = (rest >> 1) & 3, dir = rest & 1;

#ifndef NO_DN
        if (kind == 0) dn_chain(C, b, h, dir);
#endif
#ifndef NO_RET
        if (kind == 1) ret_chain(C, b, h, dir);
#endif
    }
}
}
namespace attn {
constexpr int LDT = 72;
constexpr int KS_BYTES = 64 * LDT * 2, VS_BYTES = 128 * LDT * 2, STAGE = 2 * KS_BYTES + VS_BYTES;
constexpr int EX_OFF = 0, YST_OFF = 81920;
static_assert(2 * STAGE <= YST_OFF && YST_OFF + 4 * 32 * 136 * 2 <= LDS_BYTES, "attn LDS map");
#define MFMA32(a, b, c) __builtin_amdgcn_mfma_f32_32x32x16_bf16((a), (b), (c), 0, 0, 0)
__device__ __forceinline__ void p_attn(const Ctx& C) {
    const Args& A = *C.a; LAS unsigned char* lds = C.lds;
    const bf16_t* Q1 = (const bf16_t*)(A.ws + WS_Q1); const bf16_t* K1 = (const bf16_t*)(A.ws + WS_K1); const bf16_t* VT = (const bf16_t*)(A.ws + WS_VT); bf16_t* Y1 = (bf16_t*)(A.ws + WS_Y1);
    const float lam = ((const float*)(A.ws + WS_CTL))[0];
    const int tid = C.tid, wid = C.wave, lane = C.lane, r = lane & 31, hh = lane >> 5, comp = wid & 1, qs = wid >> 1;
    for (int unit = C.vcu; unit < NB * 8 * 16; unit += C.G) {
        const int bh = unit >> 4, qb = unit & 15, b = bh >> 3, hd = bh & 7;
        const int qrow0 = b * SEQL + qb * 128 + qs * 32;
        bf16x8 qr[4];
#pragma unroll
        for (int ks = 0; ks < 4; ++ks) qr[ks] = *(const bf16x8*)(Q1 + (size_t)(qrow0 + r) * 1024 + hd * 128 + comp * 64 + 16 * ks + 8 * hh);
        u32x4 st[4];
        auto gload = [&](int kt) {
            const int krow0 = kt < 32 ? b * SEQL + 64 * kt : ML + b * CTXL + 64 * (kt - 32);
#pragma unroll
            for (int i = 0; i < 2; ++i) { const int c = tid + 512 * i; const int key = c >> 4, ch = c & 15; st[i] = *(const u32x4*)(K1 + (size_t)(krow0 + key) * 1024 + hd * 128 + ch * 8); }
#pragma unroll
            for (int i = 0; i < 2; ++i) { const int c = tid + 512 * i; const int dv = c >> 3, ch = c & 7; st[2 + i] = *(const u32x4*)(VT + (size_t)(hd * 128 + dv) * MT + krow0 + ch * 8); }
        };
        auto lstore = [&](int buf) {
            LAS unsigned char* sb = lds + buf * STAGE;
#pragma unroll
            for (int i = 0; i < 2; ++i) { const int c = tid + 512 * i; const int key = c >> 4, ch = c & 15; *(LAS u32x4*)(sb + (ch >> 3) * KS_BYTES + (key * LDT + (ch & 7) * 8) * 2) = st[i]; }
#pragma unroll
            for (int i = 0; i < 2; ++i) { const int c = tid + 512 * i; const int dv = c >> 3, ch = c & 7; *(LAS u32x4*)(sb + 2 * KS_BYTES + (dv * LDT + ch * 8) * 2) = st[2 + i]; }
        };
        gload(0); lstore(0); gload(1);
        float m_run = -1e30f, l_run = 0.f;
        f32x16 o[4];
#pragma unroll
        for (int dt = 0; dt < 4; ++dt)
#pragma unroll
            for (int i = 0; i < 16; ++i) o[dt][i] = 0.f;
        __syncthreads();
        for (int kt = 0; kt < 36; ++kt) {
            const LAS unsigned char* sb = lds + (kt & 1) * STAGE;
            const LAS bf16_t* Ks = (const LAS bf16_t*)(sb + comp * KS_BYTES); const LAS bf16_t* Vs = (const LAS bf16_t*)(sb + 2 * KS_BYTES);
            f32x16 p[2];
#pragma unroll
            for (int kk = 0; kk < 2; ++kk) {
#pragma unroll
                for (int i = 0; i < 16; ++i) p[kk][i] = 0.f;
#pragma unroll
                for (int ks = 0; ks < 4; ++ks) { const bf16x8 a = *(const LAS bf16x8*)(Ks + (32 * kk + r) * LDT + 16 * ks + 8 * hh); p[kk] = MFMA32(a, qr[ks], p[kk]); }
            }
            float mx = p[0][0];
#pragma unroll
            for (int i = 0; i < 16; ++i) { mx = fmaxf(mx, p[0][i]); mx = fmaxf(mx, p[1][i]); }
            mx = fmaxf(mx, __shfl_xor(mx, 32));
            const float m_new = fmaxf(m_run, mx); const float alpha = exp2f(m_run - m_new); m_run = m_new;
            float ls = 0.f;
#pragma unroll
            for (int kk = 0; kk < 2; ++kk)
#pragma unroll
                for (int i = 0; i < 16; ++i) { const float e = exp2f(p[kk][i] - m_new); p[kk][i] = e; ls += e; }
            l_run = l_run * alpha + ls;
#pragma unroll
            for (int dt = 0; dt < 4; ++dt) o[dt] = o[dt] * alpha;
#pragma unroll
            for (int kk = 0; kk < 2; ++kk)
#pragma unroll
                for (int s = 0; s < 2; ++s) {
                    u32x4 pw; pw.x = cvtpk(p[kk][8 * s], p[kk][8 * s + 1]); pw.y = cvtpk(p[kk][8 * s + 2], p[kk][8 * s + 3]); pw.z = cvtpk(p[kk][8 * s + 4], p[kk][8 * s + 5]); pw.w = cvtpk(p[kk][8 * s + 6], p[kk][8 * s + 7]);
                    const bf16x8 pf = __builtin_bit_cast(bf16x8, pw);
#pragma unroll
                    for (int dt = 0; dt < 4; ++dt) {
                        const LAS bf16_t* vp = Vs + (32 * dt + r) * LDT + 32 * kk + 16 * s + 4 * hh;
                        const s16x4 lo = *(const LAS s16x4*)vp, hi = *(const LAS s16x4*)(vp + 8);
                        const bf16x8 vf = __builtin_shufflevector(lo, hi, 0, 1, 2, 3, 4, 5, 6, 7);
                        o[dt] = MFMA32(vf, pf, o[dt]);
                    }
                }
            if (kt + 1 < 36) lstore((kt + 1) & 1);
            if (kt + 2 < 36) gload(kt + 2);
            __syncthreads();
        }
        l_run += __shfl_xor(l_run, 32);
        const float inv = 1.f / l_run;
        LAS float* EX = (LAS float*)(lds + EX_OFF) + qs * 128 * 32;
        if (comp == 1) {
#pragma unroll
            for (int dt = 0; dt < 4; ++dt)
#pragma unroll
                for (int i = 0; i < 16; ++i) EX[(32 * dt + crow(i, hh)) * 32 + r] = o[dt][i] * inv * lam;
        }
        __syncthreads();
        if (comp == 0) {
            float ss = 0.f;
#pragma unroll
            for (int dt = 0; dt < 4; ++dt)
#pragma unroll
                for (int i = 0; i < 16; ++i) { const float v = o[dt][i] * inv - EX[(32 * dt + crow(i, hh)) * 32 + r]; o[dt][i] = v; ss += v * v; }
            ss += __shfl_xor(ss, 32);
            const float rn = rsqrtf(ss * (1.f / 128.f) + NORM_EPS) * (1.f - LAMBDA_INIT1);
            LAS bf16_t* ys = (LAS bf16_t*)(lds + YST_OFF) + qs * 32 * 136;
#pragma unroll
            for (int dt = 0; dt < 4; ++dt)
#pragma unroll
                for (int q4 = 0; q4 < 4; ++q4) { const int dv = 32 * dt + 8 * q4 + 4 * hh; const f32x4 sw = *(const f32x4*)(A.in[IN_OSUBLN] + dv);
                    u32x2 w; w.x = cvtpk(o[dt][4 * q4] * rn * sw[0], o[dt][4 * q4 + 1] * rn * sw[1]); w.y = cvtpk(o[dt][4 * q4 + 2] * rn * sw[2], o[dt][4 * q4 + 3] * rn * sw[3]);
                    *(LAS u32x2*)(ys + r * 136 + dv) = w; }
            asm volatile("s_waitcnt lgkmcnt(0)" ::: "memory");
#pragma unroll
            for (int i = 0; i < 8; ++i) { const int row = i * 4 + (lane >> 4), ch = lane & 15; const u32x4 v = *(const LAS u32x4*)(ys + row * 136 + ch * 8);
                *(u32x4*)(Y1 + (size_t)(qrow0 + row) * 1024 + hd * 128 + ch * 8) = v; }
        }
        __syncthreads();
    }
}
}
__global__ void __launch_bounds__(NTHREADS, 2) fwd_kernel(Args args, int ph_lo, int ph_hi) {
    extern __shared__ __attribute__((aligned(16))) unsigned char lds_raw[];
    cg::grid_group grid = cg::this_grid();
    Ctx C; C.lds = (LAS unsigned char*)lds_raw; C.tid = threadIdx.x; C.lane = C.tid & 63; C.wave = __builtin_amdgcn_readfirstlane(C.tid >> 6);
    C.G = gridDim.x; C.bid = blockIdx.x; C.vcu = (C.G % 8 == 0) ? (C.bid % 8) * (C.G / 8) + C.bid / 8 : C.bid; C.a = &args;
    unsigned char* ws = args.ws;
    const float* MOD0 = (const float*)(ws + WS_MOD); const float* MOD1 = MOD0 + 17 * 6144;
    const float* lng = args.in[IN_LNG]; const float* lnb = args.in[IN_LNB];
    bf16_t* H = (bf16_t*)(ws + WS_H);
    float* XRC = (float*)(ws + WS_XRC);
#ifndef PHMASK
#define PHMASK 0xFFFFFFFFu
#endif
#define IN(k) (((PHMASK >> (k)) & 1u) && ph_lo <= (k) && (k) < ph_hi)
#define SEAM(k) do { if (IN(k) && IN((k) + 1)) grid.sync(); } while (0)
    if (IN(0)) { p0_weights_l0(C); __syncthreads(); p0_mod(C); p0_tables(C); }
    SEAM(0);
    if (IN(1)) p1_modulate_ab(C);
    SEAM(1);
    if (IN(2)) {
        pg8::Order S; S.init(1024, C.G, C.bid, pg8::GemmDesc{H, (const bf16_t*)(ws + WS_WIN), MT / 256, 16});
        epi::EpiIn E{(bf16_t*)(ws + WS_QKVR), (bf16_t*)(ws + WS_Z), (bf16_t*)(ws + WS_RQ), (bf16_t*)(ws + WS_RK), (bf16_t*)(ws + WS_RV), (bf16_t*)(ws + WS_RG), (const float*)(ws + WS_RETCS)};
        pg8::gemm_phase<epi::EpiIn>(C.lds, S, E);
    }
    SEAM(2);
    if (IN(3)) scan::p_scan(C);
    SEAM(3);
    if (IN(4)) p5_finish(C);
    SEAM(4);
    if (IN(5)) {
        pg8::Order S; S.init(1024, C.G, C.bid, pg8::GemmDesc{H, (const bf16_t*)(ws + WS_WOUT0), MT / 256, 4});
        epi::EpiRes E{args.in[IN_X], args.in[IN_CTX], args.out, XRC, MOD0 + 2048};
        pg8::gemm_phase<epi::EpiRes>(C.lds, S, E);
    }
    SEAM(5);
    if (IN(6)) p_ln(C, MT, lng, lnb, MOD0, 3072, 4096, true);
    SEAM(6);
    if (IN(7)) {
        pg8::Order S; S.init(1024, C.G, C.bid, pg8::GemmDesc{H, (const bf16_t*)(ws + WS_WGU), MT / 256, 22});
        epi::EpiGU E{(bf16_t*)(ws + WS_G), (bf16_t*)(ws + WS_U)};
        pg8::gemm_phase<epi::EpiGU>(C.lds, S, E);
    }
    SEAM(7);
    if (IN(8)) p_conv(C, 0, true);
    SEAM(8);
    if (IN(9)) {
        pg8::Order S; S.init(DFF, C.G, C.bid, pg8::GemmDesc{(const bf16_t*)(ws + WS_U), (const bf16_t*)(ws + WS_WD), MT / 256, 4});
        epi::EpiRes E{args.out, XRC, args.out, XRC, MOD0 + 5120};
        pg8::gemm_phase<epi::EpiRes>(C.lds, S, E);
    }
    SEAM(9);
    if (IN(10)) { p_ln(C, MT, lng + 1024, lnb + 1024, MOD1, 0, 1024, true); p_weights_l1(C); }
    SEAM(10);
    if (IN(11)) {
        pg8::Order S; S.init2(1024, C.G, C.bid, pg8::GemmDesc{H, (const bf16_t*)(ws + WS_WQK1), MT / 256, 8}, pg8::GemmDesc{(const bf16_t*)(ws + WS_WV1), H, 4, MT / 256});
        epi::EpiQKV1 E{(bf16_t*)(ws + WS_Q1), (bf16_t*)(ws + WS_K1), (bf16_t*)(ws + WS_VT), (const float*)(ws + WS_DIFFCS)};
        pg8::gemm_phase<epi::EpiQKV1>(C.lds, S, E);
    }
    SEAM(11);
    if (IN(12)) attn::p_attn(C);
    SEAM(12);
    if (IN(13)) {
        pg8::Order S; S.init(1024, C.G, C.bid, pg8::GemmDesc{(const bf16_t*)(ws + WS_Y1), (const bf16_t*)(ws + WS_WO1), ML / 256, 4});
        epi::EpiRes E{args.out, XRC, args.out, XRC, MOD1 + 2048};
        pg8::gemm_phase<epi::EpiRes>(C.lds, S, E);
    }
    SEAM(13);
    if (IN(14)) p_ln(C, ML, lng + 2048, lnb + 2048, MOD1, 3072, 4096, true);
    SEAM(14);
    if (IN(15)) {
        pg8::Order S; S.init(1024, C.G, C.bid, pg8::GemmDesc{H, (const bf16_t*)(ws + WS_WGU), ML / 256, 22});
        epi::EpiGU E{(bf16_t*)(ws + WS_G), (bf16_t*)(ws + WS_U)};
        pg8::gemm_phase<epi::EpiGU>(C.lds, S, E);
    }
    SEAM(15);
    if (IN(16)) p_conv(C, 1, false);
    SEAM(16);
    if (IN(17)) {
        pg8::Order S; S.init(DFF, C.G, C.bid, pg8::GemmDesc{(const bf16_t*)(ws + WS_U), (const bf16_t*)(ws + WS_WD), ML / 256, 4});
        epi::EpiRes E{args.out, XRC, args.out, XRC, MOD1 + 5120};
        pg8::gemm_phase<epi::EpiRes>(C.lds, S, E);
    }
    SEAM(17);
    if (IN(18)) p_ln(C, ML, lng + 3072, lnb + 3072, nullptr, 0, 0, false);
#undef IN
#undef SEAM
}
constexpr int N_PHASES = 19;

extern "C" void kernel_launch(void* const* d_in, const int* in_sizes, int n_in, void* d_out, int out_size, void* d_ws, size_t ws_size, hipStream_t stream) {
    static int grid = 0;
    if (grid == 0) {
        if (n_in != 23 || out_size != ML * D || ws_size < WS_END) { fprintf(stderr, "kernel_launch: unexpected problem shape (n_in %d, out %d, ws %zu)\n", n_in, out_size, ws_size); grid = -1; return; }
        int dev = 0, cus = 0, per_cu = 0;
        hipGetDevice(&dev); hipDeviceGetAttribute(&cus, hipDeviceAttributeMultiprocessorCount, dev);
        hipFuncSetAttribute((const void*)fwd_kernel, hipFuncAttributeMaxDynamicSharedMemorySize, LDS_BYTES);
        hipOccupancyMaxActiveBlocksPerMultiprocessor(&per_cu, (const void*)fwd_kernel, NTHREADS, LDS_BYTES);
        (void)hipGetLastError();
        if (per_cu < 1) { fprintf(stderr, "kernel_launch: occupancy query says %d blocks/CU\n", per_cu); per_cu = 1; }
        grid = cus;
        if (grid > cus * per_cu) grid = cus * per_cu;
    }
    if (grid < 0) return;
    Args a{};
    for (int i = 0; i < 23; ++i) a.in[i] = (const float*)d_in[i];
    a.out = (float*)d_out; a.ws = (unsigned char*)d_ws;
#ifndef MK_SPLIT
    int lo = 0, hi = N_PHASES;
    void* kargs[] = {&a, &lo, &hi};
    hipError_t e = hipLaunchCooperativeKernel((const void*)fwd_kernel, dim3(grid), dim3(NTHREADS), kargs, LDS_BYTES, stream);
    if (e != hipSuccess) fprintf(stderr, "cooperative launch failed: %s (grid %d)\n", hipGetErrorString(e), grid);
#else
    for (int p = 0; p < N_PHASES; ++p) {
        int lo = p, hi = p + 1; void* kargs[] = {&a, &lo, &hi};
        hipError_t e = hipLaunchCooperativeKernel((const void*)fwd_kernel, dim3(grid), dim3(NTHREADS), kargs, LDS_BYTES, stream);
        if (e != hipSuccess) { fprintf(stderr, "cooperative launch %d failed: %s (grid %d)\n", p, hipGetErrorString(e), grid); break; }
    }
#endif
}
```

Baseline: 5.536 ms.

## Precompute DeltaNet conv/norm/gates, swizzle scan LDS, and tile ConvFFN depthwise conv through LDS

Adds a grid-wide prep phase that runs the short conv, SiLU, L2 norms and gate cumsums for the DeltaNet heads once into workspace, so the serial chunk scans only prefetch ready operands. The scan and retention chains use swizzled LDS images with transposed ds_read_tr loads instead of scalar transposed stores, and prefetch the next chunk's inputs into registers. The ConvFFN depthwise conv is replaced by a double-buffered LDS-tiled version that uses global_load_lds. The cost is an extra grid sync, more workspace traffic, and several optional probe macros.

```diff
diff --git a/kernel.hip b/kernel.hip
--- a/kernel.hip
+++ b/kernel.hip
@@ -536,105 +536,244 @@
 #undef LDCOL
     }
 }
+namespace conv {
+constexpr int ROWB = 66 * 128, TILE = 6 * ROWB;
+static_assert(2 * TILE <= LDS_BYTES, "conv LDS");
+__device__ __forceinline__ void glds16(const void* gsrc, unsigned lds_dst) { unsigned keep;
+    asm volatile("s_mov_b32 %0, m0\n\ts_mov_b32 m0, %2\n\ts_nop 0\n\tglobal_load_lds_dwordx4 %1, off\n\ts_mov_b32 m0, %0" : "=&s"(keep) : "v"(gsrc), "s"(lds_dst) : "memory"); }
+__device__ __forceinline__ void unpack8(const u32x4 a, float (&f)[8]) {
+#pragma unroll
+    for (int e = 0; e < 4; ++e) { f[2 * e] = bflo(a[e]); f[2 * e + 1] = bfhi(a[e]); }
+}
+__device__ __forceinline__ void p_conv2(const Ctx& C, int li, bool with_ctx) {
+    const Args& A = *C.a; const bf16_t* G = (const bf16_t*)(A.ws + WS_G); bf16_t* U = (bf16_t*)(A.ws + WS_U);
+    const float* cw = A.in[IN_FCONV] + (size_t)li * 9 * DFF;
+    const int tid = C.tid, lane = C.lane, wid = C.wave, c8 = tid & 7, col = tid >> 3;
+    const int ntl = NB * 8 * 44, ntask = ntl + (with_ctx ? NB * 44 : 0);
+    LAS unsigned char* lds = C.lds;
+    for (int e = tid; e < 2 * 6 * 2 * 8; e += NTHREADS) { const int bufi = e / 96, rem = e % 96, j = rem / 16, side = (rem >> 3) & 1, ch = rem & 7;
+        *(LAS u32x4*)(lds + bufi * TILE + j * ROWB + (side ? 65 : 0) * 128 + ch * 16) = (u32x4){0u, 0u, 0u, 0u}; }
+    u32x4 un[4];
+    auto issue = [&](int task, int bufi) {
+        LAS unsigned char* buf = lds + bufi * TILE;
+        if (task < ntl) {
+            const int cb = task % 44, t2 = task / 44, rg = t2 & 7, b = t2 >> 3; const int ch0 = cb * 64;
+#pragma unroll
+            for (int k = 0; k < 6; ++k) { const int q = wid * 6 + k, j = q >> 3, i = q & 7; const int grow = rg * 4 - 1 + j;
+                if (grow >= 0 && grow < 32) {
+                    const int token = b * SEQL + grow * 64 + 8 * i + (lane >> 3);
+                    glds16(G + (size_t)token * DFF + ch0 + (lane & 7) * 8, (unsigned)__builtin_amdgcn_readfirstlane((int)(unsigned)(size_t)(buf + j * ROWB + (1 + 8 * i) * 128)));
+                } }
+            if (rg == 0) { for (int e = tid; e < 528; e += NTHREADS) *(LAS u32x4*)(buf + e * 16) = (u32x4){0u, 0u, 0u, 0u}; }
+            if (rg == 7) { for (int e = tid; e < 528; e += NTHREADS) *(LAS u32x4*)(buf + 5 * ROWB + e * 16) = (u32x4){0u, 0u, 0u, 0u}; }
+#pragma unroll
+            for (int rr = 0; rr < 4; ++rr) { const int token = b * SEQL + (rg * 4 + rr) * 64 + col; un[rr] = *(const u32x4*)(U + (size_t)token * DFF + ch0 + c8 * 8); }
+        } else {
+            const int t2 = task - ntl, cb = t2 % 44, b = t2 / 44; const int ch0 = cb * 64;
+#pragma unroll
+            for (int k = 0; k < 4; ++k) { const int q = wid * 4 + k; const int token = ML + b * CTXL + 8 * q + (lane >> 3);
+                glds16(G + (size_t)token * DFF + ch0 + (lane & 7) * 8, (unsigned)__builtin_amdgcn_readfirstlane((int)(unsigned)(size_t)(buf + (8 * q) * 128))); }
+#pragma unroll
+            for (int rr = 0; rr < 4; ++rr) { const int token = ML + b * CTXL + rr * 64 + col; un[rr] = *(const u32x4*)(U + (size_t)token * DFF + ch0 + c8 * 8); }
+        }
+    };
+    int task = C.bid, bufi = 0;
+    if (task < ntask) issue(task, 0);
+    for (; task < ntask; task += C.G, bufi ^= 1) {
+        asm volatile("s_waitcnt vmcnt(0)" ::: "memory");
+        __syncthreads();
+        u32x4 uc[4];
+#pragma unroll
+        for (int rr = 0; rr < 4; ++rr) uc[rr] = un[rr];
+        const LAS unsigned char* buf = lds + bufi * TILE;
+        const bool lat = task < ntl; const int cb = lat ? task % 44 : (task - ntl) % 44; const int ch0 = cb * 64;
+        f32x4 w[9][2];
+#pragma unroll
+        for (int q = 0; q < 9; ++q) { w[q][0] = *(const f32x4*)(cw + q * DFF + ch0 + c8 * 8); w[q][1] = *(const f32x4*)(cw + q * DFF + ch0 + c8 * 8 + 4); }
+#pragma unroll
+        for (int q = 0; q < 9; ++q) asm volatile("" : "+v"(w[q][0]), "+v"(w[q][1]));
+#pragma unroll
+        for (int rr = 0; rr < 4; ++rr) asm volatile("" : "+v"(uc[rr]));
+        __builtin_amdgcn_sched_barrier(0);
+        if (task + C.G < ntask) issue(task + C.G, bufi ^ 1);
+        __builtin_amdgcn_sched_barrier(0);
+        size_t tok0;
+        if (lat) { const int t2 = task / 44, rg = t2 & 7, b = t2 >> 3; tok0 = (size_t)b * SEQL + rg * 256; } else { const int b = (task - ntl) / 44; tok0 = (size_t)ML + b * CTXL; }
+#pragma unroll
+        for (int rr = 0; rr < 4; ++rr) {
+            float acc[8];
+#pragma unroll
+            for (int e = 0; e < 8; ++e) acc[e] = 0.f;
+            if (lat) {
+#pragma unroll
+                for (int di = 0; di < 3; ++di)
+#pragma unroll
+                    for (int dj = 0; dj < 3; ++dj) { float x[8]; unpack8(*(const LAS u32x4*)(buf + (rr + di) * ROWB + (col + dj) * 128 + c8 * 16), x);
+#pragma unroll
+                        for (int e = 0; e < 8; ++e) acc[e] += x[e] * w[di * 3 + dj][e >> 2][e & 3]; }
+            } else {
+                const int t = rr * 64 + col;
+#pragma unroll
+                for (int dj = 0; dj < 3; ++dj) { const int tt = t + dj - 1; float x[8]; const u32x4 raw = *(const LAS u32x4*)(buf + (tt < 0 ? 0 : tt > 255 ? 255 : tt) * 128 + c8 * 16); unpack8(raw, x);
+                    const float ok = (tt >= 0 && tt < 256) ? 1.f : 0.f;
+#pragma unroll
+                    for (int e = 0; e < 8; ++e) acc[e] += x[e] * ok * w[3 + dj][e >> 2][e & 3]; }
+            }
+            float uv[8]; unpack8(uc[rr], uv);
+            u32x4 o;
+#pragma unroll
+            for (int e = 0; e < 4; ++e) o[e] = cvtpk(silu_f(acc[2 * e]) * uv[2 * e], silu_f(acc[2 * e + 1]) * uv[2 * e + 1]);
+            *(u32x4*)(U + (tok0 + rr * 64 + col) * DFF + ch0 + c8 * 8) = o;
+        }
+    }
+    asm volatile("s_waitcnt vmcnt(0)" ::: "memory");
+    __syncthreads();
+}
+}
 namespace scan {
 constexpr int LDK = 136, LDC = 72;
-constexpr int S_ST = 0, S_K = 34816, S_Q = 52224, S_ACOL = 69632, S_QKM = 86016, S_TM = 95232, S_KBG = 104448, S_VB = 122880, S_CW = 141312, S_GS = 145920, S_BS = 146176;
-constexpr int R_QD = 69632, R_KDT = 87040, R_VT = 105472, R_PM = 123904;
-static_assert(S_BS + 256 <= LDS_BYTES && R_PM + 9216 <= LDS_BYTES, "scan LDS map");
+constexpr size_t WS_QP = WS_H, WS_KP = WS_H + 36 * MiB, WS_VP = 445 * MiB, WS_GCUM = 481 * MiB, WS_BETA = 483 * MiB;
+constexpr int S_ST = 0, S_KI = 34816, S_Q = 51200, S_ACOL = 68608, S_QKM = 84992, S_TM = 94208, S_KBG = 103424, S_VB = 121856, S_GS = 140288, S_BS = 140544, S_EG = 140800, S_EK = 141056;
+constexpr int R_KI = 34816, R_Q = 51200, R_VI = 68608, R_VS = 84992, R_PM = 101376;
+static_assert(S_EK + 256 <= LDS_BYTES && R_PM + 9216 <= LDS_BYTES, "scan LDS map");
 #define MFMA32(a, b, c) __builtin_amdgcn_mfma_f32_32x32x16_bf16((a), (b), (c), 0, 0, 0)
-template <int KS>
-__device__ __forceinline__ void mm(f32x16& acc, const LAS bf16_t* A, int lda, const LAS bf16_t* Bt, int ldb, int lane) {
-    const LAS bf16_t* pa = A + (lane & 31) * lda + 8 * (lane >> 5); const LAS bf16_t* pb = Bt + (lane & 31) * ldb + 8 * (lane >> 5);
-#pragma unroll
-    for (int ks = 0; ks < KS; ++ks) { const bf16x8 a = *(const LAS bf16x8*)(pa + 16 * ks); const bf16x8 b = *(const LAS bf16x8*)(pb + 16 * ks); acc = MFMA32(a, b, acc); }
-}
+typedef short v4i16_t __attribute__((ext_vector_type(4)));
+template <int CTRL> __device__ __forceinline__ float dppq(float v) { return __builtin_bit_cast(float, __builtin_amdgcn_mov_dpp(__builtin_bit_cast(int, v), CTRL, 0xF, 0xF, true)); }
 __device__ __forceinline__ f32x16 zero16() { f32x16 z;
 #pragma unroll
     for (int i = 0; i < 16; ++i) z[i] = 0.f; return z; }
+__device__ __forceinline__ int img_off(int row, int ch) { return 256 * row + 16 * (ch ^ (((row & 3) << 2) | ((row >> 2) & 3))); }
+__device__ __forceinline__ bf16x8 img_row(const LAS unsigned char* img, int r0, int ks, int lane) { return *(const LAS bf16x8*)(img + img_off(r0 + (lane & 31), 2 * ks + (lane >> 5))); }
+__device__ __forceinline__ bf16x8 img_tr(const LAS unsigned char* img, int k0, int n0, int lane) {
+    const int i = lane & 15, q = i >> 2, p = i & 3, g = lane >> 4, row = k0 + 8 * (g >> 1) + q, ch = (n0 >> 3) + 2 * (g & 1) + (p >> 1);
+    const v4i16_t lo = __builtin_amdgcn_ds_read_tr16_b64_v4i16((LAS v4i16_t*)(img + img_off(row, ch) + 8 * (p & 1)));
+    const v4i16_t hi = __builtin_amdgcn_ds_read_tr16_b64_v4i16((LAS v4i16_t*)(img + img_off(row + 4, ch) + 8 * (p & 1)));
+    return __builtin_shufflevector(lo, hi, 0, 1, 2, 3, 4, 5, 6, 7);
+}
+__device__ __forceinline__ bf16x8 pad_row(const LAS bf16_t* t, int ld, int r0, int ks, int lane) { return *(const LAS bf16x8*)(t + (r0 + (lane & 31)) * ld + 16 * ks + 8 * (lane >> 5)); }
 __device__ __forceinline__ void unpack16(const u32x4 a, const u32x4 b, float (&f)[16]) {
 #pragma unroll
     for (int e = 0; e < 4; ++e) { f[2 * e] = bflo(a[e]); f[2 * e + 1] = bfhi(a[e]); f[8 + 2 * e] = bflo(b[e]); f[8 + 2 * e + 1] = bfhi(b[e]); }
 }
-__device__ __forceinline__ void st16(LAS bf16_t* p, const float (&f)[16], float s) {
-    u32x4 a, b;
+__device__ __forceinline__ void pack16(const float (&f)[16], float s, u32x4& a, u32x4& b) {
 #pragma unroll
     for (int e = 0; e < 4; ++e) { a[e] = cvtpk(f[2 * e] * s, f[2 * e + 1] * s); b[e] = cvtpk(f[8 + 2 * e] * s, f[8 + 2 * e + 1] * s); }
-    *(LAS u32x4*)p = a; *(LAS u32x4*)(p + 8) = b;
-}
-__device__ __forceinline__ void conv16(float (&y)[16], const bf16_t* p, bool okm, bool okp, const LAS float* cw) {
-    const u32x4 z = {0u, 0u, 0u, 0u};
-    const u32x4 c0 = *(const u32x4*)p, c1 = *(const u32x4*)(p + 8);
-    const u32x4 m0 = okm ? *(const u32x4*)(p - 1536) : z, m1 = okm ? *(const u32x4*)(p - 1536 + 8) : z;
-    const u32x4 p0 = okp ? *(const u32x4*)(p + 1536) : z, p1 = okp ? *(const u32x4*)(p + 1536 + 8) : z;
-    float xm[16], xc[16], xp[16]; unpack16(m0, m1, xm); unpack16(c0, c1, xc); unpack16(p0, p1, xp);
-#pragma unroll
-    for (int e = 0; e < 16; ++e) { const float a = xm[e] * cw[e] + xc[e] * cw[384 + e] + xp[e] * cw[768 + e]; y[e] = silu_f(a); }
-}
-__device__ __forceinline__ float dppA0(float v) { return __builtin_bit_cast(float, __builtin_amdgcn_mov_dpp(__builtin_bit_cast(int, v), 0xA0, 0xF, 0xF, true)); }
-__device__ __forceinline__ float dppF5(float v) { return __builtin_bit_cast(float, __builtin_amdgcn_mov_dpp(__builtin_bit_cast(int, v), 0xF5, 0xF, 0xF, true)); }
+}
+__device__ __forceinline__ u32x2 pack4(const f32x16& v, int q4, float s0, float s1, float s2, float s3) { u32x2 w; w.x = cvtpk(v[4 * q4] * s0, v[4 * q4 + 1] * s1); w.y = cvtpk(v[4 * q4 + 2] * s2, v[4 * q4 + 3] * s3); return w; }
+
+template <int J> __device__ __forceinline__ void tsolve_step(float (&x)[16], const LAS float* ap, int p) {
+    const float xv = x[J >> 2];
+    const float xj = dppq<((J & 3) == 0 ? 0x00 : (J & 3) == 1 ? 0x55 : (J & 3) == 2 ? 0xAA : 0xFF)>(xv);
+    constexpr int G0 = (J >> 2) >> 2;
+#pragma unroll
+    for (int g = G0; g < 4; ++g) { const f32x4 a = *(const LAS f32x4*)(ap + J * 64 + 4 * g);
+#pragma unroll
+        for (int e = 0; e < 4; ++e) { const int ii = 4 * g + e;
+            if (ii > (J >> 2)) x[ii] -= a[e] * xj;
+            else if (ii == (J >> 2) && (J & 3) < 3) x[ii] -= (p > (J & 3)) ? a[e] * xj : 0.f; } }
+    if constexpr (J + 1 < 63) tsolve_step<J + 1>(x, ap, p);
+}
+__device__ __forceinline__ void p_dnprep(const Ctx& C) {
+    const Args& A = *C.a; const bf16_t* QKVR = (const bf16_t*)(A.ws + WS_QKVR); const float* AB = (const float*)(A.ws + WS_AB);
+    bf16_t* QP = (bf16_t*)(A.ws + WS_QP); bf16_t* KP = (bf16_t*)(A.ws + WS_KP); bf16_t* VP = (bf16_t*)(A.ws + WS_VP);
+    float* GC = (float*)(A.ws + WS_GCUM); float* BT = (float*)(A.ws + WS_BETA);
+    LAS float* cw = (LAS float*)C.lds;
+    for (int e = C.tid; e < 3 * 1536; e += NTHREADS) cw[e] = A.in[IN_ECONV][e];
+    __syncthreads();
+    const int tj = C.tid & 7;
+    for (int item = (C.bid * NTHREADS + C.tid) >> 3; item < MT * 4; item += (C.G * NTHREADS) >> 3) {
+        const int h = item & 3, row = item >> 2; const int t = row < ML ? (row & (SEQL - 1)) : ((row - ML) & (CTXL - 1)); const bool okm = t > 0, okp = t < (row < ML ? SEQL - 1 : CTXL - 1);
+        const bf16_t* p = QKVR + (size_t)row * 1536 + h * 128 + tj * 16;
+        float y[3][16];
+#pragma unroll
+        for (int seg = 0; seg < 3; ++seg) {
+            const bf16_t* ps = p + seg * 512; const u32x4 z = {0u, 0u, 0u, 0u};
+            const u32x4 c0 = *(const u32x4*)ps, c1 = *(const u32x4*)(ps + 8);
+            const u32x4 m0 = okm ? *(const u32x4*)(ps - 1536) : z, m1 = okm ? *(const u32x4*)(ps - 1536 + 8) : z;
+            const u32x4 p0 = okp ? *(const u32x4*)(ps + 1536) : z, p1 = okp ? *(const u32x4*)(ps + 1536 + 8) : z;
+            float xm[16], xc[16], xp[16]; unpack16(m0, m1, xm); unpack16(c0, c1, xc); unpack16(p0, p1, xp);
+            const LAS float* w = cw + seg * 512 + h * 128 + tj * 16;
+#pragma unroll
+            for (int e = 0; e < 16; ++e) y[seg][e] = silu_f(xm[e] * w[e] + xc[e] * w[1536 + e] + xp[e] * w[3072 + e]);
+        }
+        float sq = 0.f, sk = 0.f;
+#pragma unroll
+        for (int e = 0; e < 16; ++e) { sq += y[0][e] * y[0][e]; sk += y[1][e] * y[1][e]; }
+        sq += __shfl_xor(sq, 1); sq += __shfl_xor(sq, 2); sq += __shfl_xor(sq, 4);
+        sk += __shfl_xor(sk, 1); sk += __shfl_xor(sk, 2); sk += __shfl_xor(sk, 4);
+        const float rq = rsqrtf(sq + NORM_EPS) * 0.088388347648318447f, rk = rsqrtf(sk + NORM_EPS);
+        const size_t off = (size_t)row * 512 + h * 128 + tj * 16; u32x4 a, b;
+        pack16(y[0], rq, a, b); *(u32x4*)(QP + off) = a; *(u32x4*)(QP + off + 8) = b;
+        pack16(y[1], rk, a, b); *(u32x4*)(KP + off) = a; *(u32x4*)(KP + off + 8) = b;
+        pack16(y[2], 1.f, a, b); *(u32x4*)(VP + off) = a; *(u32x4*)(VP + off + 8) = b;
+    }
+    const int gw = C.vcu * NWAVES + C.wave, NGW = C.G * NWAVES;
+    for (int item = gw; item < 2 * NB * 4 * 36; item += NGW) {
+        const int n = item % 36, r2 = item / 36, h = r2 & 3, b = (r2 >> 2) & 15, dir = r2 >> 6;
+        const int base = n < 4 ? ML + b * CTXL + (dir ? 3 - n : n) * 64 : b * SEQL + (dir ? 31 - (n - 4) : (n - 4)) * 64;
+        const int row = base + (dir ? 63 - C.lane : C.lane);
+        const float av = AB[(size_t)row * 16 + dir * 4 + h] + A.in[IN_EDTB][dir * 4 + h], bv = AB[(size_t)row * 16 + 8 + dir * 4 + h];
+        const float sp = av > 20.f ? av : log1pf(__expf(av));
+        float la = -__expf(A.in[IN_EALOG][dir * 4 + h]) * sp;
+#pragma unroll
+        for (int d = 1; d < 64; d <<= 1) { const float tt = __shfl_up(la, d); if (C.lane >= d) la += tt; }
+        GC[(size_t)(dir * 4 + h) * MT + row] = la; BT[(size_t)(dir * 4 + h) * MT + row] = sigmoid_f(bv);
+    }
+}
+
+__device__ __forceinline__ void chunk_base(int n, int b, int dir, int& base) {
+    if (n < 4) base = ML + b * CTXL + (dir ? 3 - n : n) * 64; else base = b * SEQL + (dir ? 31 - (n - 4) : (n - 4)) * 64;
+}
 
 __device__ __forceinline__ void dn_chain(const Ctx& C, int b, int h, int dir) {
     const Args& A = *C.a;
-#define DN_PTRS(lds) LAS bf16_t* St = (LAS bf16_t*)((lds) + S_ST); LAS bf16_t* Kt = (LAS bf16_t*)((lds) + S_K); LAS bf16_t* Qt = (LAS bf16_t*)((lds) + S_Q); \
-    LAS float* Acol = (LAS float*)((lds) + S_ACOL); LAS bf16_t* QKm = (LAS bf16_t*)((lds) + S_QKM); LAS bf16_t* Tm = (LAS bf16_t*)((lds) + S_TM); \
-    LAS bf16_t* KBG = (LAS bf16_t*)((lds) + S_KBG); LAS bf16_t* VB = (LAS bf16_t*)((lds) + S_VB); LAS float* CW = (LAS float*)((lds) + S_CW); \
-    LAS float* GS = (LAS float*)((lds) + S_GS); LAS float* BS = (LAS float*)((lds) + S_BS);
-    const bf16_t* QKVR = (const bf16_t*)(A.ws + WS_QKVR); const float* AB = (const float*)(A.ws + WS_AB);
+    const bf16_t* QP = (const bf16_t*)(A.ws + WS_QP); const bf16_t* KP = (const bf16_t*)(A.ws + WS_KP); const bf16_t* VP = (const bf16_t*)(A.ws + WS_VP);
+    const float* GC = (const float*)(A.ws + WS_GCUM) + (size_t)(dir * 4 + h) * MT; const float* BT = (const float*)(A.ws + WS_BETA) + (size_t)(dir * 4 + h) * MT;
     bf16_t* OUT = (bf16_t*)A.out + (size_t)dir * MT * 512;
     const int tid0 = C.tid, wid = C.wave, lane0 = C.lane;
-    { DN_PTRS(C.lds) const int tid = tid0;
-    for (int e = tid; e < 1152; e += NTHREADS) { const int tap = e / 384, rem = e % 384, seg = rem >> 7, ee = rem & 127; CW[e] = A.in[IN_ECONV][tap * 1536 + seg * 512 + h * 128 + ee]; }
-    for (int e = tid; e < 8704; e += NTHREADS) ((LAS unsigned*)St)[e] = 0u; (void)Kt; (void)Qt; (void)Acol; (void)QKm; (void)Tm; (void)KBG; (void)VB; (void)GS; (void)BS; }
+    for (int e = tid0; e < 8704; e += NTHREADS) ((LAS unsigned*)(C.lds + S_ST))[e] = 0u;
     f32x16 accS[2]; accS[0] = zero16(); accS[1] = zero16();
-    const float Aexp = __expf(A.in[IN_EALOG][dir * 4 + h]), dtb = A.in[IN_EDTB][dir * 4 + h];
     const int mt = wid >> 2, nt = wid & 3;
+    u32x4 pf[6]; float pg, pb, pgl;
+    auto prefetch = [&](int n) {
+        int base; chunk_base(n, b, dir, base); const int ti = tid0 >> 3, tj = tid0 & 7;
+        const int row = base + (dir ? 63 - ti : ti); const size_t off = (size_t)row * 512 + h * 128 + tj * 16;
+        pf[0] = *(const u32x4*)(QP + off); pf[1] = *(const u32x4*)(QP + off + 8); pf[2] = *(const u32x4*)(KP + off); pf[3] = *(const u32x4*)(KP + off + 8); pf[4] = *(const u32x4*)(VP + off); pf[5] = *(const u32x4*)(VP + off + 8);
+        pg = GC[row]; pb = BT[row]; pgl = GC[base + (dir ? 0 : 63)];
+    };
+    prefetch(0);
     __syncthreads();
     for (int n = 0; n < 36; ++n) {
         int zoff = 0; asm volatile("" : "+s"(zoff));
-        LAS unsigned char* lds = C.lds + zoff; DN_PTRS(lds)
+        LAS unsigned char* lds = C.lds + zoff;
+        LAS bf16_t* St = (LAS bf16_t*)(lds + S_ST); LAS unsigned char* Ki = lds + S_KI; LAS bf16_t* Qt = (LAS bf16_t*)(lds + S_Q); LAS float* Acol = (LAS float*)(lds + S_ACOL); LAS unsigned char* NWi = lds + S_ACOL;
+        LAS bf16_t* QKm = (LAS bf16_t*)(lds + S_QKM); LAS bf16_t* Tm = (LAS bf16_t*)(lds + S_TM); LAS unsigned char* KBGi = lds + S_KBG; LAS unsigned char* VBi = lds + S_VB;
+        LAS bf16_t* VNt = (LAS bf16_t*)(lds + S_KBG); LAS bf16_t* VNs = (LAS bf16_t*)(lds + S_VB);
+        LAS float* GS = (LAS float*)(lds + S_GS); LAS float* BS = (LAS float*)(lds + S_BS); LAS float* EG = (LAS float*)(lds + S_EG); LAS float* EK = (LAS float*)(lds + S_EK);
         const int tid = tid0 + zoff, lane = lane0 + zoff, r = lane & 31, hh = lane >> 5, ti = tid >> 3, tj = tid & 7;
-        int seq0, Lseq, cidx;
-        if (n < 4) { cidx = dir ? 3 - n : n; seq0 = ML + b * CTXL; Lseq = CTXL; } else { const int m_ = n - 4; cidx = dir ? 31 - m_ : m_; seq0 = b * SEQL; Lseq = SEQL; }
-        const int base = seq0 + cidx * 64;
-        if (wid == 0) {
-            const int row = base + (dir ? 63 - lane : lane);
-            const float av = AB[(size_t)row * 16 + dir * 4 + h] + dtb, bv = AB[(size_t)row * 16 + 8 + dir * 4 + h];
-            const float sp = av > 20.f ? av : log1pf(__expf(av));
-            float la = -Aexp * sp;
-#pragma unroll
-            for (int d = 1; d < 64; d <<= 1) { const float t = __shfl_up(la, d); if (lane >= d) la += t; }
-            GS[lane] = la; BS[lane] = sigmoid_f(bv);
-        }
-        float q[16], k[16], v[16];
+        int base; chunk_base(n, b, dir, base);
         {
-            const int tokrow = base + (dir ? 63 - ti : ti); const bool okm = tokrow - 1 >= seq0, okp = tokrow + 1 < seq0 + Lseq;
-            const bf16_t* p = QKVR + (size_t)tokrow * 1536 + h * 128 + tj * 16;
-            conv16(q, p, okm, okp, CW + tj * 16); asm volatile("" ::: "memory"); conv16(k, p + 512, okm, okp, CW + 128 + tj * 16); asm volatile("" ::: "memory"); conv16(v, p + 1024, okm, okp, CW + 256 + tj * 16);
-            float sq = 0.f, sk = 0.f;
-#pragma unroll
-            for (int e = 0; e < 16; ++e) { sq += q[e] * q[e]; sk += k[e] * k[e]; }
-            sq += __shfl_xor(sq, 1); sq += __shfl_xor(sq, 2); sq += __shfl_xor(sq, 4);
-            sk += __shfl_xor(sk, 1); sk += __shfl_xor(sk, 2); sk += __shfl_xor(sk, 4);
-            const float rq = rsqrtf(sq + NORM_EPS) * 0.088388347648318447f, rk = rsqrtf(sk + NORM_EPS);
-#pragma unroll
-            for (int e = 0; e < 16; ++e) { q[e] *= rq; k[e] *= rk; }
-        }
-        __syncthreads();
-        const float g_i = GS[ti], beta_i = BS[ti], g_last = GS[63]; const float eg = __expf(g_i);
-        st16(Kt + ti * LDK + tj * 16, k, 1.f); st16(Qt + ti * LDK + tj * 16, q, 1.f);
-        { const float sb = beta_i * eg;
-#pragma unroll
-          for (int e = 0; e < 16; ++e) { KBG[(tj * 16 + e) * LDC + ti] = f2bf(k[e] * sb); VB[(tj * 16 + e) * LDC + ti] = f2bf(v[e] * beta_i); } }
+            float q[16], k[16], v[16]; unpack16(pf[0], pf[1], q); unpack16(pf[2], pf[3], k); unpack16(pf[4], pf[5], v);
+            const float g_i = pg, beta_i = pb, eg = __expf(g_i), ek = __expf(pgl - g_i);
+            *(LAS u32x4*)(Ki + img_off(ti, 2 * tj)) = pf[2]; *(LAS u32x4*)(Ki + img_off(ti, 2 * tj + 1)) = pf[3];
+            *(LAS u32x4*)(Qt + ti * LDK + tj * 16) = pf[0]; *(LAS u32x4*)(Qt + ti * LDK + tj * 16 + 8) = pf[1];
+            u32x4 a, bb; pack16(k, beta_i * eg, a, bb); *(LAS u32x4*)(KBGi + img_off(ti, 2 * tj)) = a; *(LAS u32x4*)(KBGi + img_off(ti, 2 * tj + 1)) = bb;
+            pack16(v, beta_i, a, bb); *(LAS u32x4*)(VBi + img_off(ti, 2 * tj)) = a; *(LAS u32x4*)(VBi + img_off(ti, 2 * tj + 1)) = bb;
+            if (tj == 0) { GS[ti] = g_i; BS[ti] = beta_i; EG[ti] = eg; EK[ti] = ek; }
+        }
+        const float cd = __expf(pgl);
+        if (n + 1 < 36) prefetch(n + 1);
         __syncthreads();
         {
             const int w4 = wid & 3, cm = w4 >> 1, cn = w4 & 1;
             if (!(cm == 0 && cn == 1)) {
                 f32x16 acc = zero16();
-                mm<8>(acc, (wid < 4 ? Kt : Qt) + 32 * cm * LDK, LDK, Kt + 32 * cn * LDK, LDK, lane);
+#pragma unroll
+                for (int ks = 0; ks < 8; ++ks) { const bf16x8 a = wid < 4 ? img_row(Ki, 32 * cm, ks, lane) : pad_row(Qt, LDK, 32 * cm, ks, lane); acc = MFMA32(a, img_row(Ki, 32 * cn, ks, lane), acc); }
                 const int jj = 32 * cn + r; const float gj = GS[jj];
 #pragma unroll
                 for (int reg = 0; reg < 16; ++reg) { const int ii = 32 * cm + crow(reg, hh); const float dec = __expf(fminf(GS[ii] - gj, 0.f));
-                    if (wid < 4) { if (ii > jj) Acol[jj * 64 + (ii & 1) * 32 + (ii >> 1)] = BS[ii] * acc[reg] * dec; }
+                    if (wid < 4) { Acol[jj * 64 + (ii & 3) * 16 + (ii >> 2)] = ii > jj ? BS[ii] * acc[reg] * dec : 0.f; }
                     else QKm[ii * LDC + jj] = f2bf(ii >= jj ? acc[reg] * dec : 0.f); }
             } else if (wid >= 4) {
 #pragma unroll
@@ -642,98 +781,102 @@
             }
         }
         __syncthreads();
-        st16(Qt + ti * LDK + tj * 16, q, eg);
-#ifndef NO_TSOLVE
-        if (wid < 2) {
-            const int col = tid >> 1, p = tid & 1; const LAS float* ap = Acol + p * 32;
-            float x[32];
-#pragma unroll
-            for (int ii = 0; ii < 32; ++ii) x[ii] = (2 * ii + p == col) ? 1.f : 0.f;
-#pragma unroll
-            for (int j = 0; j < 63; ++j) {
-                const float xv = x[j >> 1]; const float xj = (j & 1) ? dppF5(xv) : dppA0(xv);
-                if ((j & 1) == 0) { const float a0 = ap[j * 64 + (j >> 1)]; x[j >> 1] -= (p == 1) ? a0 * xj : 0.f; }
-#pragma unroll
-                for (int ii = (j >> 1) + 1; ii < 32; ++ii) x[ii] -= ap[j * 64 + ii] * xj;
-                asm volatile("" ::: "memory");
-            }
-#pragma unroll
-            for (int ii = 0; ii < 32; ++ii) Tm[(2 * ii + p) * LDC + col] = f2bf(x[ii]);
-        }
-#endif
+        if (wid < 4) {
+            const int col = tid >> 2, p = tid & 3; const LAS float* ap = Acol + p * 16;
+            float x[16];
+#pragma unroll
+            for (int ii = 0; ii < 16; ++ii) x[ii] = (4 * ii + p == col) ? 1.f : 0.f;
+            tsolve_step<0>(x, ap, p);
+#pragma unroll
+            for (int ii = 0; ii < 16; ++ii) Tm[(4 * ii + p) * LDC + col] = f2bf(x[ii]);
+        }
         __syncthreads();
         f32x16 uacc = zero16();
         {
-            mm<4>(uacc, Tm + 32 * mt * LDC, LDC, VB + 32 * nt * LDC, LDC, lane);
-            f32x16 wacc = zero16(); mm<4>(wacc, Tm + 32 * mt * LDC, LDC, KBG + 32 * nt * LDC, LDC, lane);
-#pragma unroll
-            for (int reg = 0; reg < 16; ++reg) Kt[(32 * mt + crow(reg, hh)) * LDK + 32 * nt + r] = f2bf(-wacc[reg]);
+#pragma unroll
+            for (int ks = 0; ks < 4; ++ks) uacc = MFMA32(pad_row(Tm, LDC, 32 * mt, ks, lane), img_tr(VBi, 16 * ks, 32 * nt, lane), uacc);
+            const int kt = wid & 3, ct = wid >> 2; f32x16 wacc = zero16();
+#pragma unroll
+            for (int ks = 0; ks < 4; ++ks) wacc = MFMA32(img_tr(KBGi, 16 * ks, 32 * kt, lane), pad_row(Tm, LDC, 32 * ct, ks, lane), wacc);
+#pragma unroll
+            for (int q4 = 0; q4 < 4; ++q4) *(LAS u32x2*)(NWi + img_off(32 * ct + r, 4 * kt + q4) + 8 * hh) = pack4(wacc, q4, -1.f, -1.f, -1.f, -1.f);
         }
         __syncthreads();
         {
-            mm<8>(uacc, Kt + 32 * mt * LDK, LDK, St + 32 * nt * LDK, LDK, lane);
-#pragma unroll
-            for (int q4 = 0; q4 < 4; ++q4) { u32x2 w; w.x = cvtpk(uacc[4 * q4], uacc[4 * q4 + 1]); w.y = cvtpk(uacc[4 * q4 + 2], uacc[4 * q4 + 3]);
-                *(LAS u32x2*)(KBG + (32 * nt + r) * LDC + 32 * mt + 8 * q4 + 4 * hh) = w; }
-            const float ek = __expf(g_last - g_i);
-#pragma unroll
-            for (int e = 0; e < 16; ++e) VB[(tj * 16 + e) * LDC + ti] = f2bf(k[e] * ek);
-        }
-        const float cd = __expf(g_last);
+#pragma unroll
+            for (int ks = 0; ks < 8; ++ks) uacc = MFMA32(img_row(NWi, 32 * mt, ks, lane), pad_row(St, LDK, 32 * nt, ks, lane), uacc);
+#pragma unroll
+            for (int q4 = 0; q4 < 4; ++q4) { const int c0 = 32 * mt + 8 * q4 + 4 * hh; const f32x4 ekv = *(const LAS f32x4*)(EK + c0);
+                *(LAS u32x2*)(VNt + (32 * nt + r) * LDC + c0) = pack4(uacc, q4, 1.f, 1.f, 1.f, 1.f);
+                *(LAS u32x2*)(VNs + (32 * nt + r) * LDC + c0) = pack4(uacc, q4, ekv[0], ekv[1], ekv[2], ekv[3]); }
+        }
         __syncthreads();
         {
             f32x16 oacc = zero16();
-            mm<8>(oacc, Qt + 32 * mt * LDK, LDK, St + 32 * nt * LDK, LDK, lane);
-            mm<4>(oacc, QKm + 32 * mt * LDC, LDC, KBG + 32 * nt * LDC, LDC, lane);
+#pragma unroll
+            for (int ks = 0; ks < 8; ++ks) oacc = MFMA32(pad_row(Qt, LDK, 32 * mt, ks, lane), pad_row(St, LDK, 32 * nt, ks, lane), oacc);
+#pragma unroll
+            for (int q4 = 0; q4 < 4; ++q4) { const f32x4 egv = *(const LAS f32x4*)(EG + 32 * mt + 8 * q4 + 4 * hh);
+#pragma unroll
+                for (int i = 0; i < 4; ++i) oacc[4 * q4 + i] *= egv[i]; }
+#pragma unroll
+            for (int ks = 0; ks < 4; ++ks) oacc = MFMA32(pad_row(QKm, LDC, 32 * mt, ks, lane), pad_row(VNt, LDC, 32 * nt, ks, lane), oacc);
 #pragma unroll
             for (int reg = 0; reg < 16; ++reg) { const int ii = 32 * mt + crow(reg, hh); const int row = base + (dir ? 63 - ii : ii);
                 OUT[(size_t)row * 512 + h * 128 + 32 * nt + r] = f2bf(oacc[reg]); }
 #pragma unroll
-            for (int t = 0; t < 2; ++t) { const int kt = mt * 2 + t; accS[t] = accS[t] * cd; mm<4>(accS[t], VB + 32 * kt * LDC, LDC, KBG + 32 * nt * LDC, LDC, lane); }
+            for (int t = 0; t < 2; ++t) { const int kt = mt * 2 + t; accS[t] = accS[t] * cd;
+#pragma unroll
+                for (int ks = 0; ks < 4; ++ks) accS[t] = MFMA32(img_tr(Ki, 16 * ks, 32 * kt, lane), pad_row(VNs, LDC, 32 * nt, ks, lane), accS[t]); }
         }
         __syncthreads();
 #pragma unroll
         for (int t = 0; t < 2; ++t) { const int kt = mt * 2 + t;
 #pragma unroll
-            for (int q4 = 0; q4 < 4; ++q4) { u32x2 w; w.x = cvtpk(accS[t][4 * q4], accS[t][4 * q4 + 1]); w.y = cvtpk(accS[t][4 * q4 + 2], accS[t][4 * q4 + 3]);
-                *(LAS u32x2*)(St + (32 * nt + r) * LDK + 32 * kt + 8 * q4 + 4 * hh) = w; } }
+            for (int q4 = 0; q4 < 4; ++q4) *(LAS u32x2*)(St + (32 * nt + r) * LDK + 32 * kt + 8 * q4 + 4 * hh) = pack4(accS[t], q4, 1.f, 1.f, 1.f, 1.f); }
     }
     __syncthreads();
 }
 
 __device__ __forceinline__ void ret_chain(const Ctx& C, int b, int h, int dir) {
     const Args& A = *C.a;
-#define RET_PTRS(lds) LAS bf16_t* St = (LAS bf16_t*)((lds) + S_ST); LAS bf16_t* Kt = (LAS bf16_t*)((lds) + S_K); LAS bf16_t* Qt = (LAS bf16_t*)((lds) + S_Q); \
-    LAS bf16_t* QD = (LAS bf16_t*)((lds) + R_QD); LAS bf16_t* KDt = (LAS bf16_t*)((lds) + R_KDT); LAS bf16_t* Vt = (LAS bf16_t*)((lds) + R_VT); LAS bf16_t* Pm = (LAS bf16_t*)((lds) + R_PM);
     const bf16_t* RQ = (const bf16_t*)(A.ws + WS_RQ); const bf16_t* RK = (const bf16_t*)(A.ws + WS_RK); const bf16_t* RV = (const bf16_t*)(A.ws + WS_RV);
     bf16_t* OUT = dir == 0 ? (bf16_t*)A.out + (size_t)2 * MT * 512 : (bf16_t*)(A.ws + WS_O3);
     const int tid0 = C.tid, wid = C.wave, lane0 = C.lane;
     for (int e = tid0; e < 8704; e += NTHREADS) ((LAS unsigned*)(C.lds + S_ST))[e] = 0u;
     f32x16 accS[2]; accS[0] = zero16(); accS[1] = zero16();
     const float lg = -__expf(A.in[IN_ERETD][dir * 4 + h]);
-    const float cdec = __expf(lg * 64.f), eqi = __expf(lg * (float)((tid0 >> 3) + 1)), eki = __expf(lg * (float)(63 - (tid0 >> 3)));
+    const float cdec = __expf(lg * 64.f), eki = __expf(lg * (float)(63 - (tid0 >> 3)));
     const int mt = wid >> 2, nt = wid & 3;
+    u32x4 pf[6];
+    auto prefetch = [&](int n) {
+        int base; chunk_base(n, b, dir, base); const int ti = tid0 >> 3, tj = tid0 & 7;
+        const int row = base + (dir ? 63 - ti : ti); const size_t off = (size_t)row * 512 + h * 128 + tj * 16;
+        pf[0] = *(const u32x4*)(RQ + off); pf[1] = *(const u32x4*)(RQ + off + 8); pf[2] = *(const u32x4*)(RK + off); pf[3] = *(const u32x4*)(RK + off + 8); pf[4] = *(const u32x4*)(RV + off); pf[5] = *(const u32x4*)(RV + off + 8);
+    };
+    prefetch(0);
     __syncthreads();
     for (int n = 0; n < 36; ++n) {
         int zoff = 0; asm volatile("" : "+s"(zoff));
-        LAS unsigned char* lds = C.lds + zoff; RET_PTRS(lds)
+        LAS unsigned char* lds = C.lds + zoff;
+        LAS bf16_t* St = (LAS bf16_t*)(lds + S_ST); LAS unsigned char* Ki = lds + R_KI; LAS bf16_t* Qt = (LAS bf16_t*)(lds + R_Q); LAS unsigned char* Vi = lds + R_VI; LAS unsigned char* Vs = lds + R_VS; LAS bf16_t* Pm = (LAS bf16_t*)(lds + R_PM);
         const int tid = tid0 + zoff, lane = lane0 + zoff, r = lane & 31, hh = lane >> 5, ti = tid >> 3, tj = tid & 7;
-        int seq0, cidx;
-        if (n < 4) { cidx = dir ? 3 - n : n; seq0 = ML + b * CTXL; } else { const int m_ = n - 4; cidx = dir ? 31 - m_ : m_; seq0 = b * SEQL; }
-        const int base = seq0 + cidx * 64;
+        int base; chunk_base(n, b, dir, base);
         {
-            const int tokrow = base + (dir ? 63 - ti : ti); const size_t off = (size_t)tokrow * 512 + h * 128 + tj * 16;
-            float q[16], k[16], v[16];
-            unpack16(*(const u32x4*)(RQ + off), *(const u32x4*)(RQ + off + 8), q); unpack16(*(const u32x4*)(RK + off), *(const u32x4*)(RK + off + 8), k); unpack16(*(const u32x4*)(RV + off), *(const u32x4*)(RV + off + 8), v);
-            st16(Qt + ti * LDK + tj * 16, q, 1.f); st16(Kt + ti * LDK + tj * 16, k, 1.f); st16(QD + ti * LDK + tj * 16, q, eqi);
-#pragma unroll
-            for (int e = 0; e < 16; ++e) { KDt[(tj * 16 + e) * LDC + ti] = f2bf(k[e] * eki); Vt[(tj * 16 + e) * LDC + ti] = f2bf(v[e]); }
-        }
+            float v[16]; unpack16(pf[4], pf[5], v);
+            *(LAS u32x4*)(Ki + img_off(ti, 2 * tj)) = pf[2]; *(LAS u32x4*)(Ki + img_off(ti, 2 * tj + 1)) = pf[3];
+            *(LAS u32x4*)(Qt + ti * LDK + tj * 16) = pf[0]; *(LAS u32x4*)(Qt + ti * LDK + tj * 16 + 8) = pf[1];
+            *(LAS u32x4*)(Vi + img_off(ti, 2 * tj)) = pf[4]; *(LAS u32x4*)(Vi + img_off(ti, 2 * tj + 1)) = pf[5];
+            u32x4 a, bb; pack16(v, eki, a, bb); *(LAS u32x4*)(Vs + img_off(ti, 2 * tj)) = a; *(LAS u32x4*)(Vs + img_off(ti, 2 * tj + 1)) = bb;
+        }
+        if (n + 1 < 36) prefetch(n + 1);
         __syncthreads();
         if (wid < 4) {
             const int cm = wid >> 1, cn = wid & 1;
             if (!(cm == 0 && cn == 1)) {
-                f32x16 acc = zero16(); mm<8>(acc, Qt + 32 * cm * LDK, LDK, Kt + 32 * cn * LDK, LDK, lane);
+                f32x16 acc = zero16();
+#pragma unroll
+                for (int ks = 0; ks < 8; ++ks) acc = MFMA32(pad_row(Qt, LDK, 32 * cm, ks, lane), img_row(Ki, 32 * cn, ks, lane), acc);
                 const int jj = 32 * cn + r;
 #pragma unroll
                 for (int reg = 0; reg < 16; ++reg) { const int ii = 32 * cm + crow(reg, hh); Pm[ii * LDC + jj] = f2bf(ii >= jj ? acc[reg] * __expf(lg * (float)(ii - jj)) : 0.f); }
@@ -745,33 +888,32 @@
         __syncthreads();
         {
             f32x16 oacc = zero16();
-            mm<4>(oacc, Pm + 32 * mt * LDC, LDC, Vt + 32 * nt * LDC, LDC, lane);
-            mm<8>(oacc, QD + 32 * mt * LDK, LDK, St + 32 * nt * LDK, LDK, lane);
+#pragma unroll
+            for (int ks = 0; ks < 8; ++ks) oacc = MFMA32(pad_row(Qt, LDK, 32 * mt, ks, lane), pad_row(St, LDK, 32 * nt, ks, lane), oacc);
+#pragma unroll
+            for (int reg = 0; reg < 16; ++reg) oacc[reg] *= __expf(lg * (float)(32 * mt + crow(reg, hh) + 1));
+#pragma unroll
+            for (int ks = 0; ks < 4; ++ks) oacc = MFMA32(pad_row(Pm, LDC, 32 * mt, ks, lane), img_tr(Vi, 16 * ks, 32 * nt, lane), oacc);
 #pragma unroll
             for (int reg = 0; reg < 16; ++reg) { const int ii = 32 * mt + crow(reg, hh); const int row = base + (dir ? 63 - ii : ii);
                 OUT[(size_t)row * 512 + h * 128 + 32 * nt + r] = f2bf(oacc[reg]); }
 #pragma unroll
-            for (int t = 0; t < 2; ++t) { const int kt = mt * 2 + t; accS[t] = accS[t] * cdec; mm<4>(accS[t], KDt + 32 * kt * LDC, LDC, Vt + 32 * nt * LDC, LDC, lane); }
+            for (int t = 0; t < 2; ++t) { const int kt = mt * 2 + t; accS[t] = accS[t] * cdec;
+#pragma unroll
+                for (int ks = 0; ks < 4; ++ks) accS[t] = MFMA32(img_tr(Ki, 16 * ks, 32 * kt, lane), img_tr(Vs, 16 * ks, 32 * nt, lane), accS[t]); }
         }
         __syncthreads();
 #pragma unroll
         for (int t = 0; t < 2; ++t) { const int kt = mt * 2 + t;
 #pragma unroll
-            for (int q4 = 0; q4 < 4; ++q4) { u32x2 w; w.x = cvtpk(accS[t][4 * q4], accS[t][4 * q4 + 1]); w.y = cvtpk(accS[t][4 * q4 + 2], accS[t][4 * q4 + 3]);
-                *(LAS u32x2*)(St + (32 * nt + r) * LDK + 32 * kt + 8 * q4 + 4 * hh) = w; } }
+            for (int q4 = 0; q4 < 4; ++q4) *(LAS u32x2*)(St + (32 * nt + r) * LDK + 32 * kt + 8 * q4 + 4 * hh) = pack4(accS[t], q4, 1.f, 1.f, 1.f, 1.f); }
     }
     __syncthreads();
 }
 __device__ __forceinline__ void p_scan(const Ctx& C) {
     for (int ch = C.bid; ch < 256; ch += C.G) {
         const int kind = ch >> 7, rest = ch & 127, b = rest >> 3, h = (rest >> 1) & 3, dir = rest & 1;
-
-#ifndef NO_DN
-        if (kind == 0) dn_chain(C, b, h, dir);
-#endif
-#ifndef NO_RET
-        if (kind == 1) ret_chain(C, b, h, dir);
-#endif
+        if (kind == 0) dn_chain(C, b, h, dir); else ret_chain(C, b, h, dir);
     }
 }
 }
@@ -914,9 +1056,20 @@
         pg8::Order S; S.init(1024, C.G, C.bid, pg8::GemmDesc{H, (const bf16_t*)(ws + WS_WIN), MT / 256, 16});
         epi::EpiIn E{(bf16_t*)(ws + WS_QKVR), (bf16_t*)(ws + WS_Z), (bf16_t*)(ws + WS_RQ), (bf16_t*)(ws + WS_RK), (bf16_t*)(ws + WS_RV), (bf16_t*)(ws + WS_RG), (const float*)(ws + WS_RETCS)};
         pg8::gemm_phase<epi::EpiIn>(C.lds, S, E);
+#ifdef PROBE_GEMM4
+        pg8::gemm_phase<epi::EpiIn>(C.lds, S, E);
+#endif
     }
     SEAM(2);
-    if (IN(3)) scan::p_scan(C);
+    if (IN(3)) { scan::p_dnprep(C);
+#ifdef PROBE_PREP
+        __syncthreads(); scan::p_dnprep(C);
+#endif
+        grid.sync(); scan::p_scan(C);
+#ifdef PROBE_SCAN
+        __syncthreads(); scan::p_scan(C);
+#endif
+    }
     SEAM(3);
     if (IN(4)) p5_finish(C);
     SEAM(4);
@@ -932,9 +1085,12 @@
         pg8::Order S; S.init(1024, C.G, C.bid, pg8::GemmDesc{H, (const bf16_t*)(ws + WS_WGU), MT / 256, 22});
         epi::EpiGU E{(bf16_t*)(ws + WS_G), (bf16_t*)(ws + WS_U)};
         pg8::gemm_phase<epi::EpiGU>(C.lds, S, E);
+#ifdef PROBE_GEMM4
+        pg8::gemm_phase<epi::EpiGU>(C.lds, S, E);
+#endif
     }
     SEAM(7);
-    if (IN(8)) p_conv(C, 0, true);
+    if (IN(8)) conv::p_conv2(C, 0, true);
     SEAM(8);
     if (IN(9)) {
         pg8::Order S; S.init(DFF, C.G, C.bid, pg8::GemmDesc{(const bf16_t*)(ws + WS_U), (const bf16_t*)(ws + WS_WD), MT / 256, 4});
@@ -948,9 +1104,16 @@
         pg8::Order S; S.init2(1024, C.G, C.bid, pg8::GemmDesc{H, (const bf16_t*)(ws + WS_WQK1), MT / 256, 8}, pg8::GemmDesc{(const bf16_t*)(ws + WS_WV1), H, 4, MT / 256});
         epi::EpiQKV1 E{(bf16_t*)(ws + WS_Q1), (bf16_t*)(ws + WS_K1), (bf16_t*)(ws + WS_VT), (const float*)(ws + WS_DIFFCS)};
         pg8::gemm_phase<epi::EpiQKV1>(C.lds, S, E);
+#ifdef PROBE_GEMM4
+        pg8::gemm_phase<epi::EpiQKV1>(C.lds, S, E);
+#endif
     }
     SEAM(11);
-    if (IN(12)) attn::p_attn(C);
+    if (IN(12)) { attn::p_attn(C);
+#ifdef PROBE_ATTN
+        __syncthreads(); attn::p_attn(C);
+#endif
+    }
     SEAM(12);
     if (IN(13)) {
         pg8::Order S; S.init(1024, C.G, C.bid, pg8::GemmDesc{(const bf16_t*)(ws + WS_Y1), (const bf16_t*)(ws + WS_WO1), ML / 256, 4});
@@ -964,9 +1127,12 @@
         pg8::Order S; S.init(1024, C.G, C.bid, pg8::GemmDesc{H, (const bf16_t*)(ws + WS_WGU), ML / 256, 22});
         epi::EpiGU E{(bf16_t*)(ws + WS_G), (bf16_t*)(ws + WS_U)};
         pg8::gemm_phase<epi::EpiGU>(C.lds, S, E);
+#ifdef PROBE_GEMM4
+        pg8::gemm_phase<epi::EpiGU>(C.lds, S, E);
+#endif
     }
     SEAM(15);
-    if (IN(16)) p_conv(C, 1, false);
+    if (IN(16)) conv::p_conv2(C, 1, false);
     SEAM(16);
     if (IN(17)) {
         pg8::Order S; S.init(DFF, C.G, C.bid, pg8::GemmDesc{(const bf16_t*)(ws + WS_U), (const bf16_t*)(ws + WS_WD), ML / 256, 4});
```

After: 4.497 ms. 1.23x faster.
